# Optimization experiments

Measured on AMD Instinct MI355X. Metric: run time of the kernel, lower is better.

## Reference

```python
"""Hybrid bidirectional encoder trunk, two layers, applied with shared weights to two request batches.

Inputs: x_prompt (BATCH, SEQ, D_MODEL), x_sample (DEC_BATCH, DEC_SEQ, D_MODEL), plus per-layer weights.
Outputs: (y_prompt (BATCH, SEQ, D_MODEL), y_sample (DEC_BATCH, DEC_SEQ, D_MODEL)).
Even layers: one combined input projection split into bidirectional gated linear attention (GLA, chunked,
low-rank decay gates, 4 heads) and FNet Fourier mixing (4 channel groups), concatenated into one output projection.
Odd layers: grouped-query softmax attention with QK RMS-norm and 2-D axial rotary positions, 128-query blocks.
Every layer is followed by a SwiGLU FFN; all sub-layers are pre-RMSNorm residual.
"""
import jax, jax.numpy as jnp
from jax import lax
import numpy as np

D_MODEL = 1024
BATCH = 8
SEQ = 4096
DEPTH = 2
DEC_BATCH = 8
DEC_SEQ = 2048

GRID_W = 64
NORM_EPS = 1e-6
GLA_HEADS = 4
GLA_DK = 64
GLA_DV = 128
GLA_RANK = 16
GLA_GATE_NORM = 16.0
GLA_CHUNK = 64
FNET_GROUPS = 4
FNET_GW = 128
ATTN_HEADS = 8
KV_HEADS = 2
HEAD_DIM = 128
ROPE_THETA = 10000.0
Q_BLOCK = 128
FFN_HIDDEN = -(-8 * D_MODEL // (3 * 256)) * 256
AB_IN = 2 * GLA_HEADS * GLA_DK + 2 * GLA_HEADS * GLA_DV + 2 * GLA_RANK + FNET_GROUPS * FNET_GW
AB_OUT = GLA_HEADS * GLA_DV + FNET_GROUPS * FNET_GW
C_IN = (ATTN_HEADS + 2 * KV_HEADS) * HEAD_DIM


def rms_norm(x, gain):
    xf = x.astype(jnp.float32)
    y = xf * lax.rsqrt(jnp.mean(xf * xf, axis=-1, keepdims=True) + NORM_EPS)
    return (y * gain.astype(jnp.float32)).astype(x.dtype)


def gla_direction(q, k, v, g):
    b_, s_, h_, dk = q.shape
    dv = v.shape[-1]
    n = s_ // GLA_CHUNK
    qc = q.reshape(b_, n, GLA_CHUNK, h_, dk)
    kc = k.reshape(b_, n, GLA_CHUNK, h_, dk)
    vc = v.reshape(b_, n, GLA_CHUNK, h_, dv)
    gc = g.reshape(b_, n, GLA_CHUNK, h_, dk)
    bcum = jnp.cumsum(gc, axis=2)
    q_in = qc * jnp.exp(bcum)
    k_in = kc * jnp.exp(-bcum)
    lower = jnp.tril(jnp.ones((GLA_CHUNK, GLA_CHUNK), dtype=bool))
    att = jnp.where(lower, jnp.einsum('bnihd,bnjhd->bnhij', q_in, k_in), 0.0)
    o_intra = jnp.einsum('bnhij,bnjhe->bnihe', att, vc)
    b_last = bcum[:, :, -1]
    d_state = jnp.einsum('bnjhd,bnjhe->bnhde', kc * jnp.exp(b_last[:, :, None] - bcum), vc)

    def step(state, inp):
        ds, dec = inp
        return dec[..., None] * state + ds, state

    init = jnp.zeros((b_, h_, dk, dv), jnp.float32)
    _, s_prev = lax.scan(step, init, (jnp.moveaxis(d_state, 1, 0), jnp.moveaxis(jnp.exp(b_last), 1, 0)))
    s_prev = jnp.moveaxis(s_prev, 0, 1)
    o_inter = jnp.einsum('bnihd,bnhde->bnihe', q_in, s_prev)
    return (o_intra + o_inter).reshape(b_, s_, h_, dv)


def ab_mixer(x, norm_g, w_in, up_f, bias_f, up_b, bias_b, out_g, w_out):
    b_, s_, _ = x.shape
    f32 = jnp.float32
    h = rms_norm(x, norm_g)
    sizes = [GLA_HEADS * GLA_DK, GLA_HEADS * GLA_DK, GLA_HEADS * GLA_DV, GLA_HEADS * GLA_DV, GLA_RANK, GLA_RANK]
    cuts = [int(c) for c in np.cumsum(sizes)]
    q, k, v, r, lf, lb, f = jnp.split(h @ w_in, cuts, axis=-1)
    q = q.astype(f32).reshape(b_, s_, GLA_HEADS, GLA_DK) * (GLA_DK ** -0.5)
    k = k.astype(f32).reshape(b_, s_, GLA_HEADS, GLA_DK)
    v = v.astype(f32).reshape(b_, s_, GLA_HEADS, GLA_DV)
    g_f = (jax.nn.log_sigmoid(lf.astype(f32) @ up_f.astype(f32) + bias_f.astype(f32)) / GLA_GATE_NORM).reshape(b_, s_, GLA_HEADS, GLA_DK)
    g_b = (jax.nn.log_sigmoid(lb.astype(f32) @ up_b.astype(f32) + bias_b.astype(f32)) / GLA_GATE_NORM).reshape(b_, s_, GLA_HEADS, GLA_DK)
    o_f = gla_direction(q, k, v, g_f)
    o_b = jnp.flip(gla_direction(jnp.flip(q, 1), jnp.flip(k, 1), jnp.flip(v, 1), jnp.flip(g_b, 1)), 1)
    o = rms_norm(o_f + o_b, out_g).reshape(b_, s_, GLA_HEADS * GLA_DV) * jax.nn.silu(r.astype(f32))
    fg = f.astype(f32).reshape(b_, s_, FNET_GROUPS, FNET_GW)
    fo = jnp.real(jnp.fft.fft2(fg, axes=(1, 3), norm='ortho')).reshape(b_, s_, FNET_GROUPS * FNET_GW)
    mixed = jnp.concatenate([o, fo], axis=-1).astype(x.dtype) @ w_out
    return x + mixed


def axial_angles(s_):
    rows = s_ // GRID_W
    row_idx = jnp.repeat(jnp.arange(rows), GRID_W).astype(jnp.float32)
    col_idx = jnp.tile(jnp.arange(GRID_W), rows).astype(jnp.float32)
    half = HEAD_DIM // 2
    inv = ROPE_THETA ** (-jnp.arange(0, half, 2, dtype=jnp.float32) / half)
    return row_idx[:, None] * inv[None, :], col_idx[:, None] * inv[None, :]


def rope_rotate(x, ang):
    m = ang.shape[-1]
    x1, x2 = x[..., :m], x[..., m:]
    c = jnp.cos(ang)[:, None, :]
    s = jnp.sin(ang)[:, None, :]
    return jnp.concatenate([x1 * c - x2 * s, x2 * c + x1 * s], axis=-1)


def apply_axial_rope(x, ang_row, ang_col):
    half = HEAD_DIM // 2
    xf = x.astype(jnp.float32)
    out = jnp.concatenate([rope_rotate(xf[..., :half], ang_row), rope_rotate(xf[..., half:], ang_col)], axis=-1)
    return out.astype(x.dtype)


def c_mixer(x, norm_g, w_in, qn_g, kn_g, w_out):
    b_, s_, _ = x.shape
    h = rms_norm(x, norm_g)
    q, k, v = jnp.split(h @ w_in, [ATTN_HEADS * HEAD_DIM, (ATTN_HEADS + KV_HEADS) * HEAD_DIM], axis=-1)
    q = rms_norm(q.reshape(b_, s_, ATTN_HEADS, HEAD_DIM), qn_g)
    k = rms_norm(k.reshape(b_, s_, KV_HEADS, HEAD_DIM), kn_g)
    v = v.reshape(b_, s_, KV_HEADS, HEAD_DIM)
    ang_row, ang_col = axial_angles(s_)
    q = apply_axial_rope(q, ang_row, ang_col)
    k = apply_axial_rope(k, ang_row, ang_col)
    group = ATTN_HEADS // KV_HEADS
    nblk = s_ // Q_BLOCK
    qb = jnp.moveaxis(q.reshape(b_, nblk, Q_BLOCK, KV_HEADS, group, HEAD_DIM), 1, 0)
    scale = HEAD_DIM ** -0.5

    def block(qblk):
        sc = jnp.einsum('bqkgd,bskd->bkgqs', qblk, k).astype(jnp.float32) * scale
        pr = jax.nn.softmax(sc, axis=-1).astype(v.dtype)
        return jnp.einsum('bkgqs,bskd->bqkgd', pr, v)

    o = lax.map(block, qb)
    o = jnp.moveaxis(o, 0, 1).reshape(b_, s_, ATTN_HEADS * HEAD_DIM)
    return x + o @ w_out


def swiglu_ffn(x, norm_g, w_gate, w_up, w_down):
    h = rms_norm(x, norm_g)
    return x + (jax.nn.silu(h @ w_gate) * (h @ w_up)) @ w_down


def trunk(x, ab_norm, ab_w_in, gla_up_f, gla_bias_f, gla_up_b, gla_bias_b, gla_out_norm, ab_w_out,
          c_norm, c_w_in, c_q_norm, c_k_norm, c_w_out, ffn_norm, ffn_w_gate, ffn_w_up, ffn_w_down):
    for i in range(DEPTH):
        j = i // 2
        if i % 2 == 0:
            x = ab_mixer(x, ab_norm[j], ab_w_in[j], gla_up_f[j], gla_bias_f[j], gla_up_b[j], gla_bias_b[j],
                         gla_out_norm[j], ab_w_out[j])
        else:
            x = c_mixer(x, c_norm[j], c_w_in[j], c_q_norm[j], c_k_norm[j], c_w_out[j])
        x = swiglu_ffn(x, ffn_norm[i], ffn_w_gate[i], ffn_w_up[i], ffn_w_down[i])
    return x


def setup_inputs(seed: int = 0) -> dict:
    key = jax.random.key(seed)
    ks = jax.random.split(key, 24)
    ne = (DEPTH + 1) // 2
    no = DEPTH // 2
    f32 = jnp.float32

    def nrm(k, shape, scale):
        return jax.random.normal(k, shape, f32) * scale

    def gain(k, shape):
        return 1.0 + 0.01 * jax.random.normal(k, shape, f32)

    return {
        'x_prompt': nrm(ks[0], (BATCH, SEQ, D_MODEL), 1.0),
        'x_sample': nrm(ks[1], (DEC_BATCH, DEC_SEQ, D_MODEL), 1.0),
        'ab_norm': gain(ks[2], (ne, D_MODEL)),
        'ab_w_in': nrm(ks[3], (ne, D_MODEL, AB_IN), D_MODEL ** -0.5),
        'gla_up_f': nrm(ks[4], (ne, GLA_RANK, GLA_HEADS * GLA_DK), GLA_RANK ** -0.5),
        'gla_bias_f': nrm(ks[5], (ne, GLA_HEADS * GLA_DK), 0.1),
        'gla_up_b': nrm(ks[6], (ne, GLA_RANK, GLA_HEADS * GLA_DK), GLA_RANK ** -0.5),
        'gla_bias_b': nrm(ks[7], (ne, GLA_HEADS * GLA_DK), 0.1),
        'gla_out_norm': gain(ks[8], (ne, GLA_DV)),
        'ab_w_out': nrm(ks[9], (ne, AB_OUT, D_MODEL), AB_OUT ** -0.5),
        'c_norm': gain(ks[10], (no, D_MODEL)),
        'c_w_in': nrm(ks[11], (no, D_MODEL, C_IN), D_MODEL ** -0.5),
        'c_q_norm': gain(ks[12], (no, HEAD_DIM)),
        'c_k_norm': gain(ks[13], (no, HEAD_DIM)),
        'c_w_out': nrm(ks[14], (no, ATTN_HEADS * HEAD_DIM, D_MODEL), (ATTN_HEADS * HEAD_DIM) ** -0.5),
        'ffn_norm': gain(ks[15], (DEPTH, D_MODEL)),
        'ffn_w_gate': nrm(ks[16], (DEPTH, D_MODEL, FFN_HIDDEN), D_MODEL ** -0.5),
        'ffn_w_up': nrm(ks[17], (DEPTH, D_MODEL, FFN_HIDDEN), D_MODEL ** -0.5),
        'ffn_w_down': nrm(ks[18], (DEPTH, FFN_HIDDEN, D_MODEL), FFN_HIDDEN ** -0.5),
    }


def reference(x_prompt, x_sample, ab_norm, ab_w_in, gla_up_f, gla_bias_f, gla_up_b, gla_bias_b, gla_out_norm,
              ab_w_out, c_norm, c_w_in, c_q_norm, c_k_norm, c_w_out, ffn_norm, ffn_w_gate, ffn_w_up, ffn_w_down):
    y_prompt = trunk(x_prompt, ab_norm, ab_w_in, gla_up_f, gla_bias_f, gla_up_b, gla_bias_b, gla_out_norm, ab_w_out,
                     c_norm, c_w_in, c_q_norm, c_k_norm, c_w_out, ffn_norm, ffn_w_gate, ffn_w_up, ffn_w_down)
    y_sample = trunk(x_sample, ab_norm, ab_w_in, gla_up_f, gla_bias_f, gla_up_b, gla_bias_b, gla_out_norm, ab_w_out,
                     c_norm, c_w_in, c_q_norm, c_k_norm, c_w_out, ffn_norm, ffn_w_gate, ffn_w_up, ffn_w_down)
    return (y_prompt, y_sample)
```

## Files before the change

kernel.hip:

```cpp
#include <hip/hip_runtime.h>
#include <hip/hip_cooperative_groups.h>
#include <cstdio>
#include <cstdint>
namespace cg = cooperative_groups;
#define DEVI __device__ __forceinline__
namespace pg8 {
#define PG8_LAS __attribute__((address_space(3)))
typedef unsigned short bf16_t;
typedef short bf16x8 __attribute__((ext_vector_type(8)));
typedef float f32x4 __attribute__((ext_vector_type(4)));
typedef unsigned u32x4 __attribute__((ext_vector_type(4)));
constexpr int BM = 256, BK = 64, HALF = 128, HTB = HALF * BK * 2  , STAGE_BYTES = 8 * HTB, NXCD = 8, WGM = 8;

__host__ __device__ __forceinline__ int lds_byte(int r, int c) { const int st = (r >> 4) * 2 + (c >> 5), rr = r & 15, cc = c & 31, ob = rr * 64 + cc * 2; return st * 1024 + (ob ^ (((ob >> 9) & 1) << 5)); }
__host__ __device__ __forceinline__ void stage_rc(int b, int& R, int& C) { const int st = b / 1024, sb = b % 1024, swz = sb ^ (((sb >> 9) & 1) << 5); R = (st >> 1) * 16 + swz / 64; C = (st & 1) * 32 + (swz % 64) / 2; }
__host__ __device__ __forceinline__ int perm32(int rho) { const int n = rho >> 4, i = rho & 15; return 8 * (i >> 2) + 4 * n + (i & 3); }

struct Unit { int pm, pn; };
struct Gemm { const bf16_t* A; const bf16_t* Bt; int M, N, K; };

struct StaticOrder {
    int nM, nN, nwg, G, c;
    __host__ __device__ void init(int M, int N, int G_, int c_) { nM = M / BM; nN = N / BM; nwg = nM * nN; G = G_; c = c_; }
    __host__ __device__ bool next(int i, Unit& u) const {
        const long L = (long)i * G + c; if (L >= nwg) return false;
        int wgid = (int)L; { const int q = nwg / NXCD, r = nwg % NXCD, xcd = wgid % NXCD, off = wgid / NXCD; wgid = (xcd < r ? xcd * (q + 1) : r * (q + 1) + (xcd - r) * q) + off; }
        const int nig = WGM * nN, gid = wgid / nig, fm = gid * WGM, gsz = (nM - fm) < WGM ? (nM - fm) : WGM;
        u.pm = fm + ((wgid % nig) % gsz); u.pn = (wgid % nig) / gsz; return true;
    }
    __device__ __forceinline__ void a_ready(const Unit&) const {}
    __device__ __forceinline__ void done(const Unit&) const {}
};

__device__ __forceinline__ unsigned cvt_pk_bf16(float lo, float hi) { unsigned r; asm volatile("v_cvt_pk_bf16_f32 %0, %1, %2" : "=v"(r) : "v"(lo), "v"(hi)); return r; }
template <class Epi, class Sched, bool ALIGN_EPI = false, bool SP2 = false>
__device__ __forceinline__ void gemm_phase(PG8_LAS unsigned char* lds, const Gemm g, const Sched& S, const Epi& E) {
    int tid_ = threadIdx.x; asm volatile("" : "+v"(tid_));
    const int tid = tid_, wid = __builtin_amdgcn_readfirstlane(tid >> 6), lane = tid & 63, wr = wid >> 2, wc = wid & 3, fr = lane & 15, fq = lane >> 4;
    const int K = g.K, nt = K / BK;
    unsigned voffA[2], voffB[2];
#pragma unroll
    for (int i = 0; i < 2; ++i) { int R, C; stage_rc(tid * 16 + i * 8192, R, C); const int Rb = Epi::PERM ? ((R & ~31) + perm32(R & 31)) : R;
        voffA[i] = (unsigned)(R * K + C) * 2u; voffB[i] = (unsigned)(Rb * K + C) * 2u; }
    const size_t kstep = (size_t)(BK * 2);
    const size_t hstep = (size_t)HALF * K * 2;
    const size_t tstep = 2 * hstep;
    const unsigned ldsw = (unsigned)wid * 1024u;
    const int aoff = lds_byte(wr * 64 + fr, fq * 8), boff = lds_byte(wc * 32 + fr, fq * 8);
#define PG8_SA(b, h) (((b) * 2 + (h)) * HTB)
#define PG8_SB(b, h) ((4 + (b) * 2 + (h)) * HTB)
#define PG8_STAGE(bufoff, gbase, voff) do { _Pragma("unroll") for (int _i = 0; _i < 2; ++_i) \
        __builtin_amdgcn_global_load_lds((const unsigned*)((const char*)(gbase) + (voff)[_i]), (PG8_LAS unsigned*)(lds + (bufoff) + ldsw + _i * 8192), 16, 0, 0); } while (0)
#define PG8_LDA(dst, b, h) do { _Pragma("unroll") for (int m = 0; m < 4; ++m) _Pragma("unroll") for (int k = 0; k < 2; ++k) dst[m][k] = *(const PG8_LAS bf16x8*)(lds + PG8_SA(b, h) + aoff + m * 2048 + k * 1024); } while (0)
#define PG8_LDB(dst, b, h) do { _Pragma("unroll") for (int n = 0; n < 2; ++n) _Pragma("unroll") for (int k = 0; k < 2; ++k) dst[n][k] = *(const PG8_LAS bf16x8*)(lds + PG8_SB(b, h) + boff + n * 2048 + k * 1024); } while (0)
#define PG8_MMA(ai, bj, At, Bt) do { __builtin_amdgcn_s_setprio(1); _Pragma("unroll") for (int m = 0; m < 4; ++m) _Pragma("unroll") for (int n = 0; n < 2; ++n) _Pragma("unroll") for (int k = 0; k < 2; ++k) \
        acc[ai][bj][m][n] = __builtin_amdgcn_mfma_f32_16x16x32_bf16(Bt[n][k], At[m][k], acc[ai][bj][m][n], 0, 0, 0); __builtin_amdgcn_s_setprio(0); } while (0)
#define PG8_WAIT_V(n) asm volatile("s_waitcnt vmcnt(" #n ")" ::: "memory")
#define PG8_WAIT_L(n) asm volatile("s_waitcnt lgkmcnt(" #n ")" ::: "memory")
#define PG8_BAR __builtin_amdgcn_s_barrier()
#define PG8_SCHED __builtin_amdgcn_sched_barrier(0)
    Unit cur, nxt; int ui = 0;
    if (!S.next(0, cur)) return;
    f32x4 acc[2][2][4][2];
#pragma unroll
    for (int a = 0; a < 2; ++a)
#pragma unroll
        for (int b = 0; b < 2; ++b)
#pragma unroll
            for (int m = 0; m < 4; ++m)
#pragma unroll
                for (int n = 0; n < 2; ++n) acc[a][b][m][n] = (f32x4){0.f, 0.f, 0.f, 0.f};
    bf16x8 At[4][2], B0[2][2], B1[2][2];
    const char* cA = (const char*)g.A + (size_t)cur.pm * tstep; const char* cB = (const char*)g.Bt + (size_t)cur.pn * tstep;
    S.a_ready(cur);
    if constexpr (SP2) {
        PG8_STAGE(PG8_SB(0, 0), cB, voffB); PG8_STAGE(PG8_SB(0, 1), cB + hstep, voffB); PG8_STAGE(PG8_SA(0, 0), cA, voffA); PG8_STAGE(PG8_SA(0, 1), cA + hstep, voffA);
        if (wr == 1) PG8_BAR;
        PG8_WAIT_V(2); PG8_BAR;
        PG8_STAGE(PG8_SB(1, 0), cB + kstep, voffB); PG8_STAGE(PG8_SA(1, 0), cA + kstep, voffA); PG8_STAGE(PG8_SB(1, 1), cB + hstep + kstep, voffB);
        PG8_WAIT_V(6); PG8_BAR;
    } else {
        PG8_STAGE(PG8_SB(0, 0), cB, voffB); PG8_STAGE(PG8_SA(0, 0), cA, voffA); PG8_STAGE(PG8_SB(0, 1), cB + hstep, voffB); PG8_STAGE(PG8_SA(0, 1), cA + hstep, voffA);
        if (wr == 1) PG8_BAR;
        PG8_WAIT_V(4); PG8_BAR;
        PG8_STAGE(PG8_SB(1, 0), cB + kstep, voffB); PG8_STAGE(PG8_SA(1, 0), cA + kstep, voffA); PG8_STAGE(PG8_SB(1, 1), cB + hstep + kstep, voffB);
        PG8_WAIT_V(6); PG8_BAR;
    }
    for (;;) {
        const bool has_next = S.next(ui + 1, nxt);
        const char* nA = has_next ? (const char*)g.A + (size_t)nxt.pm * tstep : cA; const char* nB = has_next ? (const char*)g.Bt + (size_t)nxt.pn * tstep : cB;
        for (int t = 0; t < nt; t += 2) {
            const bool last = (t == nt - 2);
            const char* a1 = cA + (size_t)(t + 1) * kstep;
            const char* a2 = last ? nA : cA + (size_t)(t + 2) * kstep; const char* b2 = last ? nB : cB + (size_t)(t + 2) * kstep;
            const char* a3 = a2 + kstep; const char* b3 = b2 + kstep;
            if (last && has_next) S.a_ready(nxt);
            if constexpr (SP2) {
            PG8_LDB(B0, 0, 0); PG8_LDB(B1, 0, 1); PG8_SCHED; PG8_LDA(At, 0, 0); PG8_STAGE(PG8_SA(1, 1), a1 + hstep, voffA);
            PG8_WAIT_V(8); PG8_WAIT_L(0); PG8_BAR; PG8_MMA(0, 0, At, B0); PG8_MMA(0, 1, At, B1); PG8_BAR; PG8_SCHED;
            PG8_LDA(At, 0, 1); PG8_STAGE(PG8_SB(0, 0), b2, voffB); PG8_STAGE(PG8_SB(0, 1), b2 + hstep, voffB); PG8_STAGE(PG8_SA(0, 0), a2, voffA);
            PG8_WAIT_V(8); PG8_WAIT_L(0); PG8_BAR; PG8_MMA(1, 0, At, B0); PG8_MMA(1, 1, At, B1); PG8_BAR; PG8_SCHED;
            PG8_LDB(B0, 1, 0); PG8_LDB(B1, 1, 1); PG8_SCHED; PG8_LDA(At, 1, 0); PG8_STAGE(PG8_SA(0, 1), a2 + hstep, voffA);
            PG8_WAIT_V(8); PG8_WAIT_L(0); PG8_BAR; PG8_MMA(0, 0, At, B0); PG8_MMA(0, 1, At, B1); PG8_BAR; PG8_SCHED;
            PG8_LDA(At, 1, 1); PG8_STAGE(PG8_SB(1, 0), b3, voffB); PG8_STAGE(PG8_SB(1, 1), b3 + hstep, voffB); PG8_STAGE(PG8_SA(1, 0), a3, voffA);
            PG8_WAIT_V(8); PG8_WAIT_L(0); PG8_BAR; PG8_MMA(1, 0, At, B0); PG8_MMA(1, 1, At, B1); PG8_BAR; PG8_SCHED;
            } else {
            PG8_LDB(B0, 0, 0); PG8_SCHED; PG8_LDA(At, 0, 0); PG8_STAGE(PG8_SA(1, 1), a1 + hstep, voffA);
            PG8_WAIT_L(8); PG8_BAR; PG8_WAIT_L(0); PG8_MMA(0, 0, At, B0); PG8_BAR; PG8_SCHED;
            PG8_LDB(B1, 0, 1); PG8_STAGE(PG8_SB(0, 0), b2, voffB);
            PG8_BAR; PG8_WAIT_L(0); PG8_MMA(0, 1, At, B1); PG8_BAR;
            PG8_LDA(At, 0, 1); PG8_STAGE(PG8_SA(0, 0), a2, voffA);
            PG8_BAR; PG8_WAIT_L(0); PG8_MMA(1, 0, At, B0); PG8_BAR; PG8_SCHED;
            PG8_STAGE(PG8_SB(0, 1), b2 + hstep, voffB);
            PG8_WAIT_V(6); PG8_BAR; PG8_MMA(1, 1, At, B1); PG8_BAR;
            PG8_LDB(B0, 1, 0); PG8_SCHED; PG8_LDA(At, 1, 0); PG8_STAGE(PG8_SA(0, 1), a2 + hstep, voffA);
            PG8_WAIT_L(8); PG8_BAR; PG8_WAIT_L(0); PG8_MMA(0, 0, At, B0); PG8_BAR; PG8_SCHED;
            PG8_LDB(B1, 1, 1); PG8_STAGE(PG8_SB(1, 0), b3, voffB);
            PG8_BAR; PG8_WAIT_L(0); PG8_MMA(0, 1, At, B1); PG8_BAR;
            PG8_LDA(At, 1, 1); PG8_STAGE(PG8_SA(1, 0), a3, voffA);
            PG8_BAR; PG8_WAIT_L(0); PG8_MMA(1, 0, At, B0); PG8_BAR; PG8_SCHED;
            PG8_STAGE(PG8_SB(1, 1), b3 + hstep, voffB);
            PG8_WAIT_V(6); PG8_BAR; PG8_MMA(1, 1, At, B1); PG8_BAR;
            }
        }
        if constexpr (ALIGN_EPI) { if (wr == 0) PG8_BAR; }
        if constexpr (!Epi::AFTER_DRAIN) { E(acc, cur, wr, wc, fr, fq); S.done(cur); }
        if (!has_next) break;
#pragma unroll
        for (int a = 0; a < 2; ++a)
#pragma unroll
            for (int b = 0; b < 2; ++b)
#pragma unroll
                for (int m = 0; m < 4; ++m)
#pragma unroll
                    for (int n = 0; n < 2; ++n) acc[a][b][m][n] = (f32x4){0.f, 0.f, 0.f, 0.f};
        cur = nxt; cA = nA; cB = nB; ++ui;
        if constexpr (ALIGN_EPI) { if (wr == 1) PG8_BAR; }
    }
    PG8_WAIT_V(0);
    if constexpr (!ALIGN_EPI) { if (wr == 0) PG8_BAR; }
    PG8_BAR;
    if constexpr (Epi::AFTER_DRAIN) { E.fused(acc, cur, wr, wc, fr, fq, lds, wid, lane); S.done(cur); }
#undef PG8_SA
#undef PG8_SB
#undef PG8_STAGE
#undef PG8_LDA
#undef PG8_LDB
#undef PG8_MMA
#undef PG8_WAIT_V
#undef PG8_WAIT_L
#undef PG8_BAR
#undef PG8_SCHED
}
}

typedef unsigned short bf16_t;
typedef short bf16x8 __attribute__((ext_vector_type(8)));
typedef float f32x4 __attribute__((ext_vector_type(4)));
typedef float f32x16 __attribute__((ext_vector_type(16)));
typedef unsigned u32x4 __attribute__((ext_vector_type(4)));
typedef unsigned u32x2 __attribute__((ext_vector_type(2)));
typedef float f32x2_t __attribute__((ext_vector_type(2)));
typedef __bf16 bf16x2_t __attribute__((ext_vector_type(2)));

constexpr int TP = 32768, TS = 16384, TT = TP + TS, DM = 1024, FFH = 2816, SP = 4096, SS = 2048;
constexpr float EPS = 1e-6f;
constexpr size_t MiB = 1u << 20;
constexpr size_t WS_CTL = 0, CTL_BYTES = 64 * 1024;
constexpr size_t WS_ROPE = 1 * MiB;
constexpr size_t WS_W_AB1 = 2 * MiB;
constexpr size_t WS_W_FT = 6 * MiB;
constexpr size_t WS_W_ABO = 8 * MiB;
constexpr size_t WS_W_GU0 = 10 * MiB;
constexpr size_t WS_W_D0 = 21 * MiB;
constexpr size_t WS_W_QKV = 27 * MiB;
constexpr size_t WS_W_CO = 30 * MiB;
constexpr size_t WS_W_GU1 = 32 * MiB;
constexpr size_t WS_W_D1 = 43 * MiB;
constexpr size_t WS_DEC = 49 * MiB;
constexpr size_t WS_DS4 = 51 * MiB;
constexpr size_t WS_DS2 = 115 * MiB;
constexpr size_t WS_H = 131 * MiB;
constexpr size_t WS_BIG = 227 * MiB;
constexpr size_t WS_QKVR = WS_BIG;
constexpr size_t WS_G = WS_BIG + 144 * MiB;
constexpr size_t WS_FOLDF = WS_BIG;
constexpr size_t WS_FOLDG = WS_BIG + 4 * MiB;
constexpr size_t WS_ACT = WS_BIG;
constexpr size_t WS_Q = WS_BIG, WS_K = WS_BIG + 96 * MiB, WS_V = WS_BIG + 120 * MiB, WS_AO = WS_BIG + 144 * MiB;
constexpr size_t WS_END = WS_BIG + 264 * MiB;
constexpr size_t OUT_YTP = 0, OUT_YTS = 64 * MiB, OUT_DST = 96 * MiB;

DEVI float bf2f(bf16_t x) { return __uint_as_float(((unsigned)x) << 16); }
DEVI unsigned pk2(float lo, float hi) { f32x2_t v = {lo, hi}; bf16x2_t b = __builtin_convertvector(v, bf16x2_t); return __builtin_bit_cast(unsigned, b); }
DEVI bf16_t f2bf(float f) { return (bf16_t)(pk2(f, 0.f) & 0xffffu); }
DEVI u32x4 pk8(f32x4 a, f32x4 b) { u32x4 w; w.x = pk2(a[0], a[1]); w.y = pk2(a[2], a[3]); w.z = pk2(b[0], b[1]); w.w = pk2(b[2], b[3]); return w; }
DEVI float wave_sum(float v) {
#pragma unroll
    for (int o = 1; o < 64; o <<= 1) v += __shfl_xor(v, o);
    return v;
}
DEVI float logsig(float z) { return fminf(z, 0.f) - log1pf(__expf(-fabsf(z))); }
DEVI float silu(float z) { return z / (1.f + __expf(-z)); }

enum { EM_AB1, EM_AB1T, EM_FNETP, EM_FNETS, EM_RESIN, EM_RES, EM_GLU, EM_QKV };
template <int MODE> struct Epi {
    static constexpr bool PERM = true, AFTER_DRAIN = false;
    bf16_t* O0; bf16_t* O1; bf16_t* O2; float* F0; const float* X0; const float* X1; const float* B0; const float* B1;
    DEVI void operator()(const f32x4 (&acc)[2][2][4][2], const pg8::Unit& u, int wr, int wc, int fr, int fq) const {
        const int rbase = u.pm * 256 + wr * 64 + fr, cb = wc * 32 + 8 * fq;
#pragma unroll
        for (int ai = 0; ai < 2; ++ai)
#pragma unroll
            for (int m = 0; m < 4; ++m) {
                const int row = rbase + ai * 128 + m * 16;
                if constexpr (MODE == EM_GLU) {
                    const f32x4 g0 = acc[ai][0][m][0], g1 = acc[ai][0][m][1], u0 = acc[ai][1][m][0], u1 = acc[ai][1][m][1];
                    f32x4 a, b;
#pragma unroll
                    for (int j = 0; j < 4; ++j) { a[j] = silu(g0[j]) * u0[j]; b[j] = silu(g1[j]) * u1[j]; }
                    *(u32x4*)(O0 + (size_t)row * FFH + u.pn * 128 + cb) = pk8(a, b);
                } else {
#pragma unroll
                    for (int bj = 0; bj < 2; ++bj) {
                        const f32x4 v0 = acc[ai][bj][m][0], v1 = acc[ai][bj][m][1];
                        const int c = bj * 128 + cb;
                        if constexpr (MODE == EM_AB1) {
                            if (u.pn < 6) { *(u32x4*)(O0 + (size_t)row * 1536 + u.pn * 256 + c) = pk8(v0, v1); }
                            else { const int dir = u.pn - 6; const float* bias = dir ? B1 : B0;
                                const f32x4 b0 = *(const f32x4*)(bias + c), b1 = *(const f32x4*)(bias + c + 4);
                                f32x4 a, b;
#pragma unroll
                                for (int j = 0; j < 4; ++j) { a[j] = logsig(v0[j] + b0[j]) * 0.0625f; b[j] = logsig(v1[j] + b1[j]) * 0.0625f; }
                                float* gp = F0 + (size_t)row * 512 + dir * 256 + c; *(f32x4*)gp = a; *(f32x4*)(gp + 4) = b; }
                        } else if constexpr (MODE == EM_AB1T) {
                            const int cc = row, t0 = u.pn * 256;
                            bf16_t* dst;
                            if (t0 < TP) { const int b = t0 >> 12, s = (t0 & 4095) + c; dst = O0 + ((size_t)(b * 512 + (cc & 511)) * 8192 + (cc >> 9) * 4096 + s); }
                            else { const int tt = t0 - TP, b = tt >> 11, s = (tt & 2047) + c; dst = O1 + ((size_t)(b * 512 + (cc & 511)) * 4096 + (cc >> 9) * 2048 + s); }
                            *(u32x4*)dst = pk8(v0, v1);
                        } else if constexpr (MODE == EM_FNETP) {
                            const int tok = (u.pn >> 1) * 4096 + row;
                            *(u32x4*)(O0 + (size_t)tok * 1024 + 512 + (u.pn & 1) * 256 + c) = pk8(v0, v1);
                        } else if constexpr (MODE == EM_FNETS) {
                            const int tok = TP + (u.pn >> 1) * 2048 + row;
                            *(u32x4*)(O0 + (size_t)tok * 1024 + 512 + (u.pn & 1) * 256 + c) = pk8(v0, v1);
                        } else if constexpr (MODE == EM_RESIN) {
                            const float* xp = (row < TP ? X0 + (size_t)row * 1024 : X1 + (size_t)(row - TP) * 1024) + u.pn * 256 + c;
                            float* op = F0 + (size_t)row * 1024 + u.pn * 256 + c;
                            const f32x4 x0 = *(const f32x4*)xp, x1 = *(const f32x4*)(xp + 4);
                            *(f32x4*)op = x0 + v0; *(f32x4*)(op + 4) = x1 + v1;
                        } else if constexpr (MODE == EM_RES) {
                            float* op = F0 + (size_t)row * 1024 + u.pn * 256 + c;
                            const f32x4 x0 = *(const f32x4*)op, x1 = *(const f32x4*)(op + 4);
                            *(f32x4*)op = x0 + v0; *(f32x4*)(op + 4) = x1 + v1;
                        } else if constexpr (MODE == EM_QKV) {
                            bf16_t* dst;
                            if (u.pn < 4) dst = O0 + (size_t)row * 1024 + u.pn * 256 + c;
                            else if (u.pn == 4) dst = O1 + (size_t)row * 256 + c;
                            else dst = O2 + (size_t)row * 256 + c;
                            *(u32x4*)dst = pk8(v0, v1);
                        }
                    }
                }
            }
    }
};

DEVI void p_fold(const float* win, const float* upf, const float* upb, float* FF, float* FG, float* tab, int gw, int NGW, int lane) {
    if (threadIdx.x < 128) tab[threadIdx.x] = cospif((float)threadIdx.x * (1.f / 64.f));
    __syncthreads();
    for (int it = gw; it < 1024 * 16; it += NGW) {
        const int k = it >> 4, cb = it & 15, cc = cb * 64 + lane, part = cc >> 9, g = (cc >> 7) & 3, l = cc & 127;
        const float* wr = win + (size_t)k * 2080 + 1568 + g * 128;
        const int sh = part ? 96 : 0;
        float acc = 0.f;
#pragma unroll 8
        for (int w = 0; w < 128; ++w) acc += wr[w] * tab[(w * l + sh) & 127];
        FF[(size_t)k * 1024 + cc] = acc;
    }
    for (int it = gw; it < 1024 * 8; it += NGW) {
        const int k = it >> 3, nb = it & 7, n = nb * 64 + lane, dir = n >> 8, nn = n & 255;
        const float* wr = win + (size_t)k * 2080 + 1536 + dir * 16;
        const float* up = dir ? upb : upf;
        float acc = 0.f;
#pragma unroll
        for (int r = 0; r < 16; ++r) acc += wr[r] * up[r * 256 + nn];
        FG[(size_t)k * 512 + n] = acc;
    }
    __syncthreads();
}
DEVI void p_dft(bf16_t* DS, int S, int logS, int gt, int NGT) {
    const int lri = logS - 2;
    const long total = (long)S << lri;
    const float nrm = rsqrtf((float)S * 128.f), xs = 2.f / (float)S;
    for (long it = gt; it < total; it += NGT) {
        const int k = (int)(it >> lri), c8 = (int)(it & ((1 << lri) - 1)), col0 = c8 * 8, part = col0 >= S, s0 = col0 - part * S;
        float v[8];
#pragma unroll
        for (int j = 0; j < 8; ++j) { const int idx = (k * (s0 + j)) & (S - 1); const float x = (float)idx * xs; v[j] = (part ? -sinpif(x) : cospif(x)) * nrm; }
        u32x4 w; w.x = pk2(v[0], v[1]); w.y = pk2(v[2], v[3]); w.z = pk2(v[4], v[5]); w.w = pk2(v[6], v[7]);
        *(u32x4*)(DS + (size_t)k * (2 * S) + col0) = w;
    }
}
DEVI void p_norm(const float* src0, const float* src1, const float* gain, bf16_t* H, int gw, int NGW, int lane) {
    f32x4 gv[4];
#pragma unroll
    for (int j = 0; j < 4; ++j) gv[j] = *((const f32x4*)gain + lane + 64 * j);
    for (int m = gw; m < TT; m += NGW) {
        const f32x4* xr = (const f32x4*)(m < TP ? src0 + (size_t)m * DM : src1 + (size_t)(m - TP) * DM) + lane;
        f32x4 v[4]; float s = 0.f;
#pragma unroll
        for (int j = 0; j < 4; ++j) { v[j] = xr[64 * j]; s += (v[j].x * v[j].x + v[j].y * v[j].y) + (v[j].z * v[j].z + v[j].w * v[j].w); }
        const float rstd = rsqrtf(wave_sum(s) * (1.f / DM) + EPS);
        u32x2* o8 = (u32x2*)(H + (size_t)m * DM) + lane;
#pragma unroll
        for (int j = 0; j < 4; ++j) { u32x2 w; w.x = pk2(v[j].x * rstd * gv[j].x, v[j].y * rstd * gv[j].y); w.y = pk2(v[j].z * rstd * gv[j].z, v[j].w * rstd * gv[j].w); o8[64 * j] = w; }
    }
}
DEVI void tr_item(const float* W, int ld, int col0, bf16_t* WT, int Kd, int drow0, float scale, float* scr, int k0, int n0, int lane) {
#pragma unroll 8
    for (int i = 0; i < 32; ++i) { const int kk = 2 * i + (lane >> 5); scr[kk * 33 + (lane & 31)] = W[(size_t)(k0 + kk) * ld + col0 + n0 + (lane & 31)]; }
    asm volatile("s_waitcnt lgkmcnt(0)" ::: "memory");
    const int c = lane & 7;
#pragma unroll
    for (int j = 0; j < 4; ++j) { const int n = (lane >> 3) + 8 * j; const float* s = scr + (8 * c) * 33 + n;
        u32x4 o; o.x = pk2(s[0] * scale, s[33] * scale); o.y = pk2(s[66] * scale, s[99] * scale); o.z = pk2(s[132] * scale, s[165] * scale); o.w = pk2(s[198] * scale, s[231] * scale);
        *(u32x4*)(WT + (size_t)(drow0 + n) * Kd + k0 + 8 * c) = o; }
    asm volatile("s_waitcnt lgkmcnt(0)" ::: "memory");
}
template <int MAP> DEVI bool tr_mat(int& r, const float* W, int ld, int col0, int K, int ncols, bf16_t* WT, int drow, float scale, float* scr, int lane) {
    const int nblk = ncols >> 5, cnt = (K >> 6) * nblk;
    if (r >= cnt) { r -= cnt; return false; }
    const int kb = r / nblk, nb = r - kb * nblk, n0 = nb * 32;
    int d0 = drow + n0;
    if (MAP == 1) d0 = (n0 >> 7) * 256 + (n0 & 127);
    if (MAP == 2) d0 = (n0 >> 7) * 256 + 128 + (n0 & 127);
    tr_item(W, ld, col0, WT, K, d0, scale, scr, kb * 64, n0, lane);
    return true;
}

constexpr int GP = 144;
constexpr int L_QF = 0, L_QB = 9216, L_KF = 18432, L_KB = 27648, L_VT = 36864, L_ATF = 55296, L_ATB = 64512, L_SPF = 73728, L_SPB = 92160, L_SEG = 110592;
constexpr int L_KDF = 0, L_KDB = 9216;
DEVI int crow(int r, int hi) { return (r & 3) + 8 * (r >> 2) + 4 * hi; }
DEVI bf16x8 ldf(const unsigned char* base, int row, int ks, int hi) { return *(const bf16x8*)(base + row * GP + ks * 32 + hi * 16); }

DEVI void gla_prefix(const float* G, int tok0, int h, float* SEG, int tid, float (&bF)[8], float (&bB)[8], float& totF, float& totB) {
    const int d = tid & 63, sg = tid >> 6;
    float gf[8], gb[8];
#pragma unroll
    for (int i = 0; i < 8; ++i) { const float* p = G + (size_t)(tok0 + 8 * sg + i) * 512 + h * 64 + d; gf[i] = p[0]; gb[i] = p[256]; }
    bF[0] = gf[0];
#pragma unroll
    for (int i = 1; i < 8; ++i) bF[i] = bF[i - 1] + gf[i];
    bB[7] = gb[7];
#pragma unroll
    for (int i = 6; i >= 0; --i) bB[i] = bB[i + 1] + gb[i];
    SEG[sg * 64 + d] = bF[7]; SEG[512 + sg * 64 + d] = bB[0];
    __syncthreads();
    float offF = 0.f, offB = 0.f; totF = 0.f; totB = 0.f;
#pragma unroll
    for (int s = 0; s < 8; ++s) { const float a = SEG[s * 64 + d], b = SEG[512 + s * 64 + d]; totF += a; totB += b; if (s < sg) offF += a; if (s > sg) offB += b; }
#pragma unroll
    for (int i = 0; i < 8; ++i) { bF[i] += offF; bB[i] += offB; }
}
DEVI void gla_stage_vt(const bf16_t* QKVR, int tok0, int h, unsigned char* VT, int tid) {
    const int e = tid & 127, s4 = tid >> 7;
    unsigned w[8];
#pragma unroll
    for (int i = 0; i < 8; ++i) {
        const unsigned lo = QKVR[(size_t)(tok0 + 16 * s4 + 2 * i) * 1536 + 512 + h * 128 + e], hi = QKVR[(size_t)(tok0 + 16 * s4 + 2 * i + 1) * 1536 + 512 + h * 128 + e];
        w[i] = lo | (hi << 16); }
    u32x4 a = {w[0], w[1], w[2], w[3]}, b = {w[4], w[5], w[6], w[7]};
    *(u32x4*)(VT + e * GP + s4 * 32) = a; *(u32x4*)(VT + e * GP + s4 * 32 + 16) = b;
}
DEVI void gla_a_item(int item, const bf16_t* QKVR, const float* G, bf16_t* DST, float* DEC, unsigned char* lds, int tid, int wave, int lane) {
    const int n = item >> 2, h = item & 3, tok0 = n * 64, d = tid & 63, sg = tid >> 6;
    float bF[8], bB[8], totF, totB;
    gla_prefix(G, tok0, h, (float*)(lds + L_SEG), tid, bF, bB, totF, totB);
    float kf[8], kb[8];
#pragma unroll
    for (int i = 0; i < 8; ++i) { const float kk = bf2f(QKVR[(size_t)(tok0 + 8 * sg + i) * 1536 + 256 + h * 64 + d]); kf[i] = kk * __expf(totF - bF[i]); kb[i] = kk * __expf(totB - bB[i]); }
    { u32x4 a = {pk2(kf[0], kf[1]), pk2(kf[2], kf[3]), pk2(kf[4], kf[5]), pk2(kf[6], kf[7])}, b = {pk2(kb[0], kb[1]), pk2(kb[2], kb[3]), pk2(kb[4], kb[5]), pk2(kb[6], kb[7])};
      *(u32x4*)(lds + L_KDF + d * GP + sg * 16) = a; *(u32x4*)(lds + L_KDB + d * GP + sg * 16) = b; }
    if (sg == 0) { DEC[(size_t)(item * 2) * 64 + d] = __expf(totF); DEC[(size_t)(item * 2 + 1) * 64 + d] = __expf(totB); }
    gla_stage_vt(QKVR, tok0, h, lds + L_VT, tid);
    __syncthreads();
    { const int dir = wave >> 2, et = wave & 3, r32 = lane & 31, hi = lane >> 5;
      const unsigned char* KD = lds + (dir ? L_KDB : L_KDF);
      f32x16 c0 = {}, c1 = {};
#pragma unroll
      for (int ks = 0; ks < 4; ++ks) { const bf16x8 b = ldf(lds + L_VT, 32 * et + r32, ks, hi), a0 = ldf(KD, r32, ks, hi), a1 = ldf(KD, 32 + r32, ks, hi);
          c0 = __builtin_amdgcn_mfma_f32_32x32x16_bf16(a0, b, c0, 0, 0, 0); c1 = __builtin_amdgcn_mfma_f32_32x32x16_bf16(a1, b, c1, 0, 0, 0); }
      bf16_t* dst = DST + (size_t)(item * 2 + dir) * 8192 + (32 * et + r32) * 64 + 4 * hi;
#pragma unroll
      for (int q = 0; q < 4; ++q) { u32x2 w0 = {pk2(c0[4 * q], c0[4 * q + 1]), pk2(c0[4 * q + 2], c0[4 * q + 3])}, w1 = {pk2(c1[4 * q], c1[4 * q + 1]), pk2(c1[4 * q + 2], c1[4 * q + 3])};
          *(u32x2*)(dst + 8 * q) = w0; *(u32x2*)(dst + 32 + 8 * q) = w1; } }
    __syncthreads();
}
DEVI void p_scan(bf16_t* DST, const float* DEC, int gt) {
    const int combo = gt >> 10, el = gt & 1023, e = el >> 3, d0 = (el & 7) * 8;
    const int seq = combo >> 3, h = (combo >> 1) & 3, dir = combo & 1;
    const int nch = seq < 8 ? 64 : 32, n0 = seq < 8 ? seq * 64 : 512 + (seq - 8) * 32;
    float S[8];
#pragma unroll
    for (int j = 0; j < 8; ++j) S[j] = 0.f;
    for (int st0 = 0; st0 < nch; st0 += 4) {
        u32x4 ds[4]; f32x4 dc0[4], dc1[4];
#pragma unroll
        for (int u = 0; u < 4; ++u) { const int n = dir ? nch - 1 - (st0 + u) : st0 + u; const size_t item = (size_t)((n0 + n) * 4 + h) * 2 + dir;
            ds[u] = *(const u32x4*)(DST + item * 8192 + e * 64 + d0); dc0[u] = *(const f32x4*)(DEC + item * 64 + d0); dc1[u] = *(const f32x4*)(DEC + item * 64 + d0 + 4); }
#pragma unroll
        for (int u = 0; u < 4; ++u) { const int n = dir ? nch - 1 - (st0 + u) : st0 + u; const size_t item = (size_t)((n0 + n) * 4 + h) * 2 + dir;
            u32x4 w = {pk2(S[0], S[1]), pk2(S[2], S[3]), pk2(S[4], S[5]), pk2(S[6], S[7])};
            *(u32x4*)(DST + item * 8192 + e * 64 + d0) = w;
            S[0] = dc0[u][0] * S[0] + __uint_as_float(ds[u][0] << 16); S[1] = dc0[u][1] * S[1] + __uint_as_float(ds[u][0] & 0xffff0000u);
            S[2] = dc0[u][2] * S[2] + __uint_as_float(ds[u][1] << 16); S[3] = dc0[u][3] * S[3] + __uint_as_float(ds[u][1] & 0xffff0000u);
            S[4] = dc1[u][0] * S[4] + __uint_as_float(ds[u][2] << 16); S[5] = dc1[u][1] * S[5] + __uint_as_float(ds[u][2] & 0xffff0000u);
            S[6] = dc1[u][2] * S[6] + __uint_as_float(ds[u][3] << 16); S[7] = dc1[u][3] * S[7] + __uint_as_float(ds[u][3] & 0xffff0000u); }
    }
}
DEVI void gla_c_item(int item, const bf16_t* QKVR, const float* G, const bf16_t* DST, const float* outg, bf16_t* MIX, unsigned char* lds, int tid, int wave, int lane) {
    const int n = item >> 2, h = item & 3, tok0 = n * 64, d = tid & 63, sg = tid >> 6, r32 = lane & 31, hi = lane >> 5;
    float bF[8], bB[8], totF, totB;
    gla_prefix(G, tok0, h, (float*)(lds + L_SEG), tid, bF, bB, totF, totB);
    bf16_t* QF = (bf16_t*)(lds + L_QF); bf16_t* QB = (bf16_t*)(lds + L_QB); bf16_t* KF = (bf16_t*)(lds + L_KF); bf16_t* KB = (bf16_t*)(lds + L_KB);
#pragma unroll
    for (int i = 0; i < 8; ++i) { const bf16_t* tr = QKVR + (size_t)(tok0 + 8 * sg + i) * 1536 + h * 64 + d; const float qv = bf2f(tr[0]), kv = bf2f(tr[256]);
        const int o = (8 * sg + i) * (GP / 2) + d;
        QF[o] = f2bf(qv * __expf(bF[i])); KF[o] = f2bf(kv * __expf(-bF[i])); QB[o] = f2bf(qv * __expf(bB[i])); KB[o] = f2bf(kv * __expf(-bB[i])); }
    gla_stage_vt(QKVR, tok0, h, lds + L_VT, tid);
#pragma unroll
    for (int p = 0; p < 2; ++p) { const int row = (tid >> 3) + 64 * p, c = tid & 7;
        *(u32x4*)(lds + L_SPF + row * GP + c * 16) = *(const u32x4*)(DST + (size_t)(item * 2) * 8192 + row * 64 + c * 8);
        *(u32x4*)(lds + L_SPB + row * GP + c * 16) = *(const u32x4*)(DST + (size_t)(item * 2 + 1) * 8192 + row * 64 + c * 8); }
    __syncthreads();
    { const int dir = wave >> 2, it = (wave >> 1) & 1, jt = wave & 1;
      const unsigned char* Qd = lds + (dir ? L_QB : L_QF); const unsigned char* Kd = lds + (dir ? L_KB : L_KF);
      f32x16 c = {};
#pragma unroll
      for (int ks = 0; ks < 4; ++ks) c = __builtin_amdgcn_mfma_f32_32x32x16_bf16(ldf(Qd, 32 * it + r32, ks, hi), ldf(Kd, 32 * jt + r32, ks, hi), c, 0, 0, 0);
      bf16_t* AT = (bf16_t*)(lds + (dir ? L_ATB : L_ATF));
      const int j = 32 * jt + r32;
#pragma unroll
      for (int r = 0; r < 16; ++r) { const int i = 32 * it + crow(r, hi); const bool keep = dir ? (j >= i) : (j <= i); AT[i * (GP / 2) + j] = f2bf(keep ? c[r] : 0.f); } }
    __syncthreads();
    { const int it = wave >> 2, et = wave & 3;
      f32x16 o = {};
#pragma unroll
      for (int dir = 0; dir < 2; ++dir) {
          const unsigned char* AT = lds + (dir ? L_ATB : L_ATF); const unsigned char* Qd = lds + (dir ? L_QB : L_QF); const unsigned char* SPd = lds + (dir ? L_SPB : L_SPF);
#pragma unroll
          for (int ks = 0; ks < 4; ++ks) o = __builtin_amdgcn_mfma_f32_32x32x16_bf16(ldf(AT, 32 * it + r32, ks, hi), ldf(lds + L_VT, 32 * et + r32, ks, hi), o, 0, 0, 0);
#pragma unroll
          for (int ks = 0; ks < 4; ++ks) o = __builtin_amdgcn_mfma_f32_32x32x16_bf16(ldf(Qd, 32 * it + r32, ks, hi), ldf(SPd, 32 * et + r32, ks, hi), o, 0, 0, 0); }
      __syncthreads();
      float* OB = (float*)lds;
#pragma unroll
      for (int r = 0; r < 16; ++r) OB[(32 * it + crow(r, hi)) * 132 + 32 * et + r32] = o[r]; }
    __syncthreads();
    { const int i = tid >> 3, s8 = tid & 7; const float* OB = (const float*)lds + i * 132 + 16 * s8;
      f32x4 v[4]; float ss = 0.f;
#pragma unroll
      for (int q = 0; q < 4; ++q) { v[q] = *(const f32x4*)(OB + 4 * q); ss += (v[q].x * v[q].x + v[q].y * v[q].y) + (v[q].z * v[q].z + v[q].w * v[q].w); }
      ss += __shfl_xor(ss, 1); ss += __shfl_xor(ss, 2); ss += __shfl_xor(ss, 4);
      const float rstd = rsqrtf(ss * (1.f / 128.f) + EPS);
      const int tok = tok0 + i;
      const u32x4 r0 = *(const u32x4*)(QKVR + (size_t)tok * 1536 + 1024 + h * 128 + 16 * s8), r1 = *(const u32x4*)(QKVR + (size_t)tok * 1536 + 1024 + h * 128 + 16 * s8 + 8);
      float y[16];
#pragma unroll
      for (int q = 0; q < 4; ++q) { const f32x4 g = *(const f32x4*)(outg + 16 * s8 + 4 * q);
          const unsigned w0 = q < 2 ? r0[2 * q] : r1[2 * (q - 2)], w1 = q < 2 ? r0[2 * q + 1] : r1[2 * (q - 2) + 1];
          y[4 * q + 0] = v[q].x * rstd * g.x * silu(__uint_as_float(w0 << 16)); y[4 * q + 1] = v[q].y * rstd * g.y * silu(__uint_as_float(w0 & 0xffff0000u));
          y[4 * q + 2] = v[q].z * rstd * g.z * silu(__uint_as_float(w1 << 16)); y[4 * q + 3] = v[q].w * rstd * g.w * silu(__uint_as_float(w1 & 0xffff0000u)); }
      u32x4 a = {pk2(y[0], y[1]), pk2(y[2], y[3]), pk2(y[4], y[5]), pk2(y[6], y[7])}, b = {pk2(y[8], y[9]), pk2(y[10], y[11]), pk2(y[12], y[13]), pk2(y[14], y[15])};
      bf16_t* mp = MIX + (size_t)tok * 1024 + h * 128 + 16 * s8;
      *(u32x4*)mp = a; *(u32x4*)(mp + 8) = b; }
    __syncthreads();
}

DEVI void p_qkrope(bf16_t* Q, bf16_t* K, const float* qg, const float* kg, const float2* rope, int gw, int NGW, int lane) {
    const int i = lane & 31, hh = lane >> 5;
    float gq[4], gk[4];
#pragma unroll
    for (int j = 0; j < 4; ++j) { gq[j] = qg[32 * j + i]; gk[j] = kg[32 * j + i]; }
    for (int t = gw; t < TT; t += NGW) {
        const int s = t < TP ? (t & 4095) : ((t - TP) & 2047);
        const float2 rr = rope[(s >> 6) * 32 + i], rc = rope[(s & 63) * 32 + i];
#pragma unroll
        for (int p = 0; p < 5; ++p) {
            const int slot = 2 * p + hh;
            bf16_t* base = slot < 8 ? Q + (size_t)t * 1024 + slot * 128 : K + (size_t)t * 256 + (slot - 8) * 128;
            float x[4]; float ss = 0.f;
#pragma unroll
            for (int j = 0; j < 4; ++j) { x[j] = bf2f(base[32 * j + i]); ss += x[j] * x[j]; }
            ss += __shfl_xor(ss, 1); ss += __shfl_xor(ss, 2); ss += __shfl_xor(ss, 4); ss += __shfl_xor(ss, 8); ss += __shfl_xor(ss, 16);
            const float rstd = rsqrtf(ss * (1.f / 128.f) + EPS);
#pragma unroll
            for (int j = 0; j < 4; ++j) x[j] *= rstd * (slot < 8 ? gq[j] : gk[j]);
            base[i] = f2bf(x[0] * rr.x - x[1] * rr.y); base[32 + i] = f2bf(x[1] * rr.x + x[0] * rr.y);
            base[64 + i] = f2bf(x[2] * rc.x - x[3] * rc.y); base[96 + i] = f2bf(x[3] * rc.x + x[2] * rc.y);
        }
    }
}
namespace attn {
using bf16 = unsigned short;
constexpr int   D = 128, NW = 8, QBLK = 32, KVBLK = 64;
constexpr float SCALE = 0.088388347648318440f;
constexpr float THR = 8.f;
constexpr int SDEPTH = 2;
constexpr int LDQ = 1024, LDK = 256, LDO = 1024;
constexpr size_t SHM_V = KVBLK * D * 2, SHM_K = KVBLK * D * 2, SHM_ATTN = 2 * SHM_V + 2 * SHM_K + NW * 64 * 4;
using bf16x8 = __attribute__((ext_vector_type(8))) short;
using s16x4  = __attribute__((ext_vector_type(4))) short;
using f32x16 = __attribute__((ext_vector_type(16))) float;
using f32x8  = __attribute__((ext_vector_type(8))) float;
using u32x4  = __attribute__((ext_vector_type(4))) unsigned;
#define KSWZ(row, colB) ((row) * 256 + ((colB) ^ (((row) & 7) << 4)))
#define SBAR() __builtin_amdgcn_sched_barrier(0)
__device__ __forceinline__ int crow(int r, int hi) { return (r & 3) + 8 * (r >> 2) + 4 * hi; }
__device__ __forceinline__ unsigned cvtpk(float lo, float hi) {
  unsigned r; asm volatile("v_cvt_pk_bf16_f32 %0, %1, %2" : "=v"(r) : "v"(lo), "v"(hi)); return r;
}
template <typename TIn> struct Stage;
template <> struct Stage<bf16>  { using T = bf16x8;
  __device__ static __forceinline__ T ld8(const bf16* p) { return *reinterpret_cast<const bf16x8*>(p); }
  __device__ static __forceinline__ bf16x8 tobf(T x) { return x; } };
template <> struct Stage<float> { using T = f32x8;
  __device__ static __forceinline__ T ld8(const float* p) { return *reinterpret_cast<const f32x8*>(p); }
  __device__ static __forceinline__ bf16x8 tobf(T x) {
    u32x4 w = {cvtpk(x[0], x[1]), cvtpk(x[2], x[3]), cvtpk(x[4], x[5]), cvtpk(x[6], x[7])}; return *reinterpret_cast<bf16x8*>(&w); } };

__device__ __forceinline__ void partialSM(f32x16& p0, f32x16& p1, float& m_reg, float& mn, float& alpha) {
  constexpr float C = SCALE * 1.4426950408889634f;
  float pmax = p0[0]; for (int r = 1; r < 16; ++r) pmax = fmaxf(pmax, p0[r]); for (int r = 0; r < 16; ++r) pmax = fmaxf(pmax, p1[r]);
  { auto rr = __builtin_amdgcn_permlane32_swap(__float_as_uint(pmax), __float_as_uint(pmax), false, false);
    pmax = fmaxf(__uint_as_float(rr[0]), __uint_as_float(rr[1])); }
  if (__builtin_expect(__all(pmax - m_reg <= THR / SCALE), 1)) { mn = m_reg; alpha = 1.f; }
  else { mn = fmaxf(m_reg, pmax); alpha = __builtin_amdgcn_exp2f((m_reg - mn) * C); m_reg = mn; }
  float mnC = -mn * C;
  for (int r = 0; r < 16; ++r) p0[r] = fmaf(p0[r], C, mnC); for (int r = 0; r < 16; ++r) p1[r] = fmaf(p1[r], C, mnC);
  for (int r = 0; r < 16; ++r) p0[r] = __builtin_amdgcn_exp2f(p0[r]);
}
__device__ __forceinline__ void finishSM(f32x16& p0, f32x16& p1, float alpha, float& l_reg, bf16x8& pa0, bf16x8& pa1, bf16x8& pa2, bf16x8& pa3) {
  for (int r = 0; r < 16; ++r) p1[r] = __builtin_amdgcn_exp2f(p1[r]);
  float ps = 0; for (int r = 0; r < 16; ++r) ps += p0[r]; for (int r = 0; r < 16; ++r) ps += p1[r];
  { auto rr = __builtin_amdgcn_permlane32_swap(__float_as_uint(ps), __float_as_uint(ps), false, false);
    ps = __uint_as_float(rr[0]) + __uint_as_float(rr[1]); }
  l_reg = l_reg * alpha + ps;
#define PK4(P, BASE, OUT) do { unsigned a0 = cvtpk(P[BASE + 0], P[BASE + 1]), a1 = cvtpk(P[BASE + 2], P[BASE + 3]);   \
    unsigned b0 = cvtpk(P[BASE + 4], P[BASE + 5]), b1 = cvtpk(P[BASE + 6], P[BASE + 7]);                              \
    auto r0 = __builtin_amdgcn_permlane32_swap(a0, b0, false, false); auto r1 = __builtin_amdgcn_permlane32_swap(a1, b1, false, false); \
    u32x4 w = {r0[0], r1[0], r0[1], r1[1]}; OUT = *reinterpret_cast<bf16x8*>(&w); } while (0)
  PK4(p0, 0, pa0); PK4(p0, 8, pa1); PK4(p1, 0, pa2); PK4(p1, 8, pa3);
#undef PK4
}
__device__ __forceinline__ void qkt(f32x16& p0, f32x16& p1, const bf16* Ks, const bf16x8* qr, int r32, int hi) {
  p0 = f32x16{}; p1 = f32x16{};
  for (int d0 = 0; d0 < 8; ++d0) { int cb = (d0 * 16 + hi * 8) * 2;
    bf16x8 b0 = *reinterpret_cast<const bf16x8*>((const char*)Ks + KSWZ(r32, cb));
    bf16x8 b1 = *reinterpret_cast<const bf16x8*>((const char*)Ks + KSWZ(32 + r32, cb));
    p0 = __builtin_amdgcn_mfma_f32_32x32x16_bf16(b0, qr[d0], p0, 0, 0, 0);
    p1 = __builtin_amdgcn_mfma_f32_32x32x16_bf16(b1, qr[d0], p1, 0, 0, 0); }
}
__device__ __forceinline__ int v_st(int k, int c) { const int kk = (k & ~0xC) | ((k & 4) << 1) | ((k & 8) >> 1); return ((kk >> 3) * 4 + (c >> 5)) * 512 + ((kk & 7) * 32 + (c & 31)) * 2; }
__device__ __forceinline__ int v_rd_base(int lane) { return ((lane & 3) << 3) | (((lane >> 2) & 3) << 6) | (((lane >> 4) & 1) << 5) | (((lane >> 5) & 1) << 8); }
constexpr int v_rd_off(int d0, int ks, int half) { return d0 * 512 + ks * 4096 + half * 2048; }
template <int OFF> __device__ __forceinline__ s16x4 tr_read(int vb) {
  s16x4 r; asm volatile("ds_read_b64_tr_b16 %0, %1 offset:%2" : "=&v"(r) : "v"(vb), "i"(OFF) : "memory"); return r;
}
template <int D0> __device__ __forceinline__ void pv_one(f32x16& od, int vb, bf16x8 pa0, bf16x8 pa1, bf16x8 pa2, bf16x8 pa3) {
  const s16x4 l0 = tr_read<v_rd_off(D0, 0, 0)>(vb), h0 = tr_read<v_rd_off(D0, 0, 1)>(vb), l1 = tr_read<v_rd_off(D0, 1, 0)>(vb), h1 = tr_read<v_rd_off(D0, 1, 1)>(vb);
  const s16x4 l2 = tr_read<v_rd_off(D0, 2, 0)>(vb), h2 = tr_read<v_rd_off(D0, 2, 1)>(vb), l3 = tr_read<v_rd_off(D0, 3, 0)>(vb), h3 = tr_read<v_rd_off(D0, 3, 1)>(vb);
  asm volatile("s_waitcnt lgkmcnt(0)" ::: "memory"); SBAR();
#define PK(L, H) (bf16x8){L[0], L[1], L[2], L[3], H[0], H[1], H[2], H[3]}
  od = __builtin_amdgcn_mfma_f32_32x32x16_bf16(pa0, PK(l0, h0), od, 0, 0, 0);
  od = __builtin_amdgcn_mfma_f32_32x32x16_bf16(pa1, PK(l1, h1), od, 0, 0, 0);
  od = __builtin_amdgcn_mfma_f32_32x32x16_bf16(pa2, PK(l2, h2), od, 0, 0, 0);
  od = __builtin_amdgcn_mfma_f32_32x32x16_bf16(pa3, PK(l3, h3), od, 0, 0, 0);
#undef PK
}
__device__ __forceinline__ void pv_d0(f32x16* o, int vb, bf16x8 pa0, bf16x8 pa1, bf16x8 pa2, bf16x8 pa3) {
  pv_one<0>(o[0], vb, pa0, pa1, pa2, pa3); pv_one<1>(o[1], vb, pa0, pa1, pa2, pa3); pv_one<2>(o[2], vb, pa0, pa1, pa2, pa3); pv_one<3>(o[3], vb, pa0, pa1, pa2, pa3);
}

template <typename TQ>
__device__ __forceinline__ void attn_dense_body(const TQ* __restrict__ Qb, const bf16* __restrict__ Kh, const bf16* __restrict__ Vh,
                                                bf16* __restrict__ Ob, int seq, char* lds) {
  using St = Stage<bf16>; using SQ = Stage<TQ>;
  const int tid = threadIdx.x, wid = __builtin_amdgcn_readfirstlane(tid >> 6), lane = tid & 63, r32 = lane & 31, hi = lane >> 5;
  bf16* V_lds = (bf16*)lds; bf16* K_lds = (bf16*)(lds + 2 * SHM_V);
  float* ws = (float*)(lds + 2 * SHM_V + 2 * SHM_K) + wid * 64; float* li_l = ws; float* al_l = ws + 32;
  float m_reg = -1e30f, l_reg = 0; f32x16 o[4] = {}; bf16x8 qr[8];
  const TQ* Qw = Qb + (long)(wid * QBLK + r32) * LDQ + hi * 8;
#pragma unroll
  for (int d0 = 0; d0 < 8; ++d0) qr[d0] = SQ::tobf(SQ::ld8(Qw + d0 * 16));
  const int sr = tid >> 4, sc = (tid & 15) * 8, vst0 = v_st(sr, sc), vst1 = v_st(32 + sr, sc);
  const int vb0 = (int)(uintptr_t)V_lds + v_rd_base(lane);
  struct { typename St::T vs0, vs1, ks0, ks1; } sr_[SDEPTH];
#define SLOAD(i, k0) do { sr_[i].vs0 = St::ld8(&Vh[(long)((k0) + sr) * LDK + sc]); sr_[i].vs1 = St::ld8(&Vh[(long)((k0) + 32 + sr) * LDK + sc]); \
    sr_[i].ks0 = St::ld8(&Kh[(long)((k0) + sr) * LDK + sc]); sr_[i].ks1 = St::ld8(&Kh[(long)((k0) + 32 + sr) * LDK + sc]); } while (0)
#define SWRITE(b, i) do { *(bf16x8*)((char*)V_lds + (b) * SHM_V + vst0) = St::tobf(sr_[i].vs0);          \
    *(bf16x8*)((char*)V_lds + (b) * SHM_V + vst1) = St::tobf(sr_[i].vs1); int kc = sc * 2;               \
    *(bf16x8*)((char*)K_lds + (b) * SHM_K + KSWZ(sr, kc)) = St::tobf(sr_[i].ks0);                       \
    *(bf16x8*)((char*)K_lds + (b) * SHM_K + KSWZ(32 + sr, kc)) = St::tobf(sr_[i].ks1); } while (0)
#define SWAIT() do { if constexpr (SDEPTH == 2) asm volatile("s_waitcnt vmcnt(4)" ::: "memory"); else asm volatile("s_waitcnt vmcnt(0)" ::: "memory"); } while (0)
#define RESC(a) do { if (__any((a) < 1.f)) { if (hi == 0) al_l[r32] = (a); asm volatile("s_waitcnt lgkmcnt(0)" ::: "memory"); \
    for (int d = 0; d < 4; ++d) for (int r = 0; r < 16; ++r) o[d][r] *= al_l[crow(r, hi)]; } } while (0)
  f32x16 pA0, pA1, pB0, pB1; float mnA, mnB, alA, alB; bf16x8 pa0, pa1, pa2, pa3; const int NT = seq / KVBLK;
  constexpr int SE = 0, SO = SDEPTH - 1;
  SLOAD(SE, 0); asm volatile("s_waitcnt vmcnt(0)" ::: "memory"); SWRITE(0, SE); __syncthreads();
  qkt(pA0, pA1, K_lds, qr, r32, hi); partialSM(pA0, pA1, m_reg, mnA, alA);
  SLOAD(SO, KVBLK); if constexpr (SDEPTH == 2) { if (2 < NT) SLOAD(SE, 2 * KVBLK); }
  SWAIT(); SWRITE(1, SO); __syncthreads();
  for (int j = 1; j + 1 < NT; j += 2) {
    SBAR(); qkt(pB0, pB1, (bf16*)((char*)K_lds + SHM_K), qr, r32, hi);
    finishSM(pA0, pA1, alA, l_reg, pa0, pa1, pa2, pa3); SBAR();
    SLOAD(SO, (j + SDEPTH) * KVBLK); SBAR();
    pv_d0(o, vb0, pa0, pa1, pa2, pa3); partialSM(pB0, pB1, m_reg, mnB, alB);
    __syncthreads(); SWAIT(); SWRITE(0, SE);
    RESC(alB); __syncthreads();
    SBAR(); qkt(pA0, pA1, K_lds, qr, r32, hi);
    finishSM(pB0, pB1, alB, l_reg, pa0, pa1, pa2, pa3); SBAR();
    if (SDEPTH == 1 || j + 3 < NT) SLOAD(SE, (j + 1 + SDEPTH) * KVBLK); SBAR();
    pv_d0(o, vb0 + (int)SHM_V, pa0, pa1, pa2, pa3); partialSM(pA0, pA1, m_reg, mnA, alA);
    __syncthreads(); SWAIT(); SWRITE(1, SO);
    RESC(alA); __syncthreads();
  }
  SBAR(); qkt(pB0, pB1, (bf16*)((char*)K_lds + SHM_K), qr, r32, hi);
  finishSM(pA0, pA1, alA, l_reg, pa0, pa1, pa2, pa3); SBAR();
  pv_d0(o, vb0, pa0, pa1, pa2, pa3); partialSM(pB0, pB1, m_reg, mnB, alB);
  __syncthreads(); RESC(alB);
  finishSM(pB0, pB1, alB, l_reg, pa0, pa1, pa2, pa3); SBAR();
  pv_d0(o, vb0 + (int)SHM_V, pa0, pa1, pa2, pa3);
  if (hi == 0) li_l[r32] = l_reg; asm volatile("s_waitcnt lgkmcnt(0)" ::: "memory");
  float rli[16];
#pragma unroll
  for (int r = 0; r < 16; ++r) rli[r] = __builtin_amdgcn_rcpf(li_l[crow(r, hi)]);
  bf16* Ow = Ob + (long)(wid * QBLK) * LDO;
#pragma unroll
  for (int r = 0; r < 16; ++r) { int orow = crow(r, hi);
    for (int d0 = 0; d0 < 4; ++d0) Ow[(long)orow * LDO + d0 * 32 + r32] = (bf16)(cvtpk(o[d0][r] * rli[r], 0.f) & 0xffffu); }
#undef SLOAD
#undef SWRITE
#undef SWAIT
#undef RESC
}

#undef KSWZ
#undef SBAR
}

constexpr int LDS_BYTES = 135168;
struct Args { const float* in[19]; float* out; unsigned char* ws; };
#define LAS3 __attribute__((address_space(3)))

#define RLX_AGENT __ATOMIC_RELAXED, __HIP_MEMORY_SCOPE_AGENT
#define XB_TMO      128
#define XB_XCNT(j)  (256  + 64 * (j))
#define XB_XSUB(j)  (1280 + 64 * (j))
#define XB_XGEN(j)  (2304 + 64 * (j))
#define XB_TOP      3328
#define XB_TOPGEN   3392
#define XCD_BAR_WORDS 3456
#define XB_SPIN_CAP (1u << 18)

__device__ __forceinline__ unsigned xb_ld(unsigned* p)              { return __hip_atomic_load(p, __ATOMIC_RELAXED, __HIP_MEMORY_SCOPE_AGENT); }
__device__ __forceinline__ unsigned xb_add(unsigned* p, unsigned v) { return __hip_atomic_fetch_add(p, v, __ATOMIC_RELAXED, __HIP_MEMORY_SCOPE_AGENT); }
__device__ __forceinline__ unsigned xb_xcc_id() { return (unsigned)__builtin_amdgcn_s_getreg((3 << 11) | 20) & 0xFu; }
#define XB_SPIN(cond, bar) do { unsigned _sp = 0; while (cond) { __builtin_amdgcn_s_sleep(1); \
    if ((++_sp & 255u) == 0u) { if (xb_ld(&(bar)[XB_TMO])) break; if (_sp > XB_SPIN_CAP) { atomicAdd(&(bar)[XB_TMO], 1u); break; } } } } while (0)

struct XcdBarrier {
    unsigned* bar; unsigned x;
    volatile LAS3 unsigned* st;
};

__device__ __forceinline__ XcdBarrier xcd_barrier_post(unsigned* bar, volatile LAS3 unsigned* st) {
    XcdBarrier b; b.bar = bar; b.x = xb_xcc_id(); b.st = st;
    if (threadIdx.x == 0) (void)xb_add(&bar[XB_XCNT(b.x)], 1u);
    return b;
}
__device__ __forceinline__ void xcd_barrier_complete(unsigned* bar, unsigned x, unsigned& nloc, unsigned& nx) {
    const unsigned G = gridDim.x * gridDim.y * gridDim.z;
    unsigned sum, cnt, mine, sp = 0u;
    for (;;) {
        sum = 0u; cnt = 0u; mine = 0u;
#pragma unroll
        for (unsigned j = 0; j < 16; ++j) { const unsigned c = xb_ld(&bar[XB_XCNT(j)]); sum += c; cnt += (c > 0u) ? 1u : 0u; mine = (j == x) ? c : mine; }
        if (sum == G) break;
        __builtin_amdgcn_s_sleep(1);
        if ((++sp & 255u) == 0u) { if (xb_ld(&bar[XB_TMO])) break; if (sp > XB_SPIN_CAP) { atomicAdd(&bar[XB_TMO], 1u); break; } }
    }
    nloc = mine > 0u ? mine : 1u; nx = cnt > 0u ? cnt : 1u;
}

__device__ __forceinline__ void xcd_barrier(const XcdBarrier& b) {
    asm volatile("s_waitcnt vmcnt(0)" ::: "memory");
    __syncthreads();
    if (threadIdx.x == 0) {
        unsigned* bar = b.bar;
        __builtin_amdgcn_s_waitcnt(0);
        unsigned nloc = b.st[0], nx = b.st[1];
        if (nloc == 0u) { xcd_barrier_complete(bar, b.x, nloc, nx); b.st[0] = nloc; b.st[1] = nx; }
        const unsigned old = xb_add(&bar[XB_XSUB(b.x)], 1u);
        const unsigned gen = old / nloc;
        if (old + 1u == (gen + 1u) * nloc) {
            __builtin_amdgcn_fence(__ATOMIC_RELEASE, "agent");
            asm volatile("s_waitcnt vmcnt(0)" ::: "memory");
            const unsigned og = xb_add(&bar[XB_TOP], 1u);
            const unsigned tg = og / nx;
            if (og + 1u == (tg + 1u) * nx) xb_add(&bar[XB_TOPGEN], 1u);
            else XB_SPIN(xb_ld(&bar[XB_TOPGEN]) == tg, bar);
            __builtin_amdgcn_fence(__ATOMIC_ACQUIRE, "agent");
            xb_add(&bar[XB_XGEN(b.x)], 1u);
            asm volatile("s_waitcnt vmcnt(0)" ::: "memory");
        } else {
            XB_SPIN(xb_ld(&bar[XB_XGEN(b.x)]) == gen, bar);
            __builtin_amdgcn_fence(__ATOMIC_ACQUIRE, "agent");
            asm volatile("s_waitcnt vmcnt(0)" ::: "memory");
        }
    }
    __syncthreads();
}

constexpr int MISC_OFF = 131072;
constexpr int CW_BAR = 4096;
typedef const __attribute__((address_space(4))) Args* CArgsP;
#ifndef PHM
#define PHM 0xFFFFFFu
#endif
#ifndef PROBE_GLU
#define PROBE_GLU 0
#endif
#ifndef PROBE_ATTN
#define PROBE_ATTN 0
#endif
#define PH(b) ((PHM >> (b)) & 1u)
#define PHASE_VARS \
    CArgsP ap = (CArgsP)__builtin_amdgcn_kernarg_segment_ptr(); asm volatile("" : "+s"(ap)); \
    int tid = threadIdx.x; asm volatile("" : "+v"(tid)); \
    const int lane = tid & 63, wave = __builtin_amdgcn_readfirstlane(tid >> 6); \
    const int G = gridDim.x, bx = blockIdx.x, gw = bx * 8 + wave, NGW = G * 8, gt = bx * 512 + tid, NGT = G * 512; \
    unsigned char* ws = ap->ws; float* out = ap->out; bf16_t* H = (bf16_t*)(ws + WS_H); \
    (void)lane; (void)gw; (void)NGW; (void)gt; (void)NGT; (void)out; (void)H; (void)bx; (void)G;
#define GRID_SYNC_CG() cg::this_grid().sync()
#define GRID_SYNC() do { CArgsP ap_ = (CArgsP)__builtin_amdgcn_kernarg_segment_ptr(); asm volatile("" : "+s"(ap_)); \
    XcdBarrier b_; b_.bar = (unsigned*)(ap_->ws + WS_CTL) + CW_BAR; b_.x = xb_xcc_id(); b_.st = (volatile LAS3 unsigned*)(lds3 + MISC_OFF); xcd_barrier(b_); } while (0)

template <int LAYER> DEVI void ffn_block(LAS3 unsigned char* lds3) {
    { PHASE_VARS
      if (PH(17)) p_norm(out, out + (size_t)TP * DM, ap->in[15] + LAYER * 1024, H, gw, NGW, lane); }
    GRID_SYNC();
    { PHASE_VARS
      for (int rep_ = 0; rep_ < (PROBE_GLU ? 2 : 1); ++rep_) if (PH(18)) { pg8::Gemm g{H, (const bf16_t*)(ws + (LAYER ? WS_W_GU1 : WS_W_GU0)), TT, 2 * FFH, 1024}; pg8::StaticOrder S; S.init(TT, 2 * FFH, G, bx);
        Epi<EM_GLU> E{(bf16_t*)(ws + WS_ACT), nullptr, nullptr, nullptr, nullptr, nullptr, nullptr, nullptr};
        pg8::gemm_phase<Epi<EM_GLU>, pg8::StaticOrder, true, true>(lds3, g, S, E); } }
    GRID_SYNC();
    { PHASE_VARS
      if (PH(19)) { pg8::Gemm g{(const bf16_t*)(ws + WS_ACT), (const bf16_t*)(ws + (LAYER ? WS_W_D1 : WS_W_D0)), TT, 1024, FFH}; pg8::StaticOrder S; S.init(TT, 1024, G, bx);
        Epi<EM_RES> E{nullptr, nullptr, nullptr, out, nullptr, nullptr, nullptr, nullptr};
        pg8::gemm_phase<Epi<EM_RES>, pg8::StaticOrder, true, true>(lds3, g, S, E); } }
}

__global__ void __launch_bounds__(512, 2) mega_fwd(Args a_unused) {
    extern __shared__ __attribute__((aligned(16))) unsigned char lds[];
    LAS3 unsigned char* lds3 = (LAS3 unsigned char*)lds;
    { if (threadIdx.x < 32) ((LAS3 unsigned*)(lds3 + MISC_OFF))[threadIdx.x] = 0u;
      __syncthreads();
      CArgsP ap0 = (CArgsP)__builtin_amdgcn_kernarg_segment_ptr();
      (void)xcd_barrier_post((unsigned*)(ap0->ws + WS_CTL) + CW_BAR, (volatile LAS3 unsigned*)(lds3 + MISC_OFF)); }
    { PHASE_VARS
      if (PH(0)) p_fold(ap->in[3], ap->in[4], ap->in[6], (float*)(ws + WS_FOLDF), (float*)(ws + WS_FOLDG), (float*)lds, gw, NGW, lane);
      if (PH(1)) { p_dft((bf16_t*)(ws + WS_DS4), 4096, 12, gt, NGT); p_dft((bf16_t*)(ws + WS_DS2), 2048, 11, gt, NGT); }
      if (gt < 2048) { const int idx = gt >> 5, i = gt & 31; const float inv = powf(10000.f, -(float)(2 * i) * (1.f / 64.f)); const float ang = (float)idx * inv;
          ((float2*)(ws + WS_ROPE))[gt] = make_float2((float)cos((double)ang), (float)sin((double)ang)); }
      if (PH(2)) p_norm(ap->in[0], ap->in[1], ap->in[2], H, gw, NGW, lane); }
    GRID_SYNC_CG();
    { PHASE_VARS
      if (PH(3)) { float* scr = (float*)(lds + wave * 16384);
      const float* win = ap->in[3];
      for (int it = gw; it < 11776; it += NGW) { int r = it;
          if (tr_mat<0>(r, win, 2080, 0, 1024, 256, (bf16_t*)(ws + WS_W_AB1), 0, 0.125f, scr, lane)) continue;
          if (tr_mat<0>(r, win, 2080, 256, 1024, 1280, (bf16_t*)(ws + WS_W_AB1), 256, 1.f, scr, lane)) continue;
          if (tr_mat<0>(r, (const float*)(ws + WS_FOLDG), 512, 0, 1024, 512, (bf16_t*)(ws + WS_W_AB1), 1536, 1.f, scr, lane)) continue;
          if (tr_mat<0>(r, (const float*)(ws + WS_FOLDF), 1024, 0, 1024, 1024, (bf16_t*)(ws + WS_W_FT), 0, 1.f, scr, lane)) continue;
          if (tr_mat<0>(r, ap->in[9], 1024, 0, 1024, 1024, (bf16_t*)(ws + WS_W_ABO), 0, 1.f, scr, lane)) continue;
          if (tr_mat<1>(r, ap->in[16], FFH, 0, 1024, FFH, (bf16_t*)(ws + WS_W_GU0), 0, 1.f, scr, lane)) continue;
          if (tr_mat<2>(r, ap->in[17], FFH, 0, 1024, FFH, (bf16_t*)(ws + WS_W_GU0), 0, 1.f, scr, lane)) continue;
          if (tr_mat<0>(r, ap->in[18], 1024, 0, FFH, 1024, (bf16_t*)(ws + WS_W_D0), 0, 1.f, scr, lane)) continue;
          if (tr_mat<0>(r, ap->in[11], 1536, 0, 1024, 1536, (bf16_t*)(ws + WS_W_QKV), 0, 1.f, scr, lane)) continue;
          if (tr_mat<0>(r, ap->in[14], 1024, 0, 1024, 1024, (bf16_t*)(ws + WS_W_CO), 0, 1.f, scr, lane)) continue;
          if (tr_mat<1>(r, ap->in[16] + (size_t)1024 * FFH, FFH, 0, 1024, FFH, (bf16_t*)(ws + WS_W_GU1), 0, 1.f, scr, lane)) continue;
          if (tr_mat<2>(r, ap->in[17] + (size_t)1024 * FFH, FFH, 0, 1024, FFH, (bf16_t*)(ws + WS_W_GU1), 0, 1.f, scr, lane)) continue;
          if (tr_mat<0>(r, ap->in[18] + (size_t)1024 * FFH, 1024, 0, FFH, 1024, (bf16_t*)(ws + WS_W_D1), 0, 1.f, scr, lane)) continue;
      } } }
    GRID_SYNC();
    { PHASE_VARS
      if (PH(4)) { pg8::Gemm g{H, (const bf16_t*)(ws + WS_W_AB1), TT, 2048, 1024}; pg8::StaticOrder S; S.init(TT, 2048, G, bx);
        Epi<EM_AB1> E{(bf16_t*)(ws + WS_QKVR), nullptr, nullptr, (float*)(ws + WS_G), nullptr, nullptr, ap->in[5], ap->in[7]};
        pg8::gemm_phase<Epi<EM_AB1>, pg8::StaticOrder, true, true>(lds3, g, S, E); } }
    { PHASE_VARS
      if (PH(5)) { pg8::Gemm g{(const bf16_t*)(ws + WS_W_FT), H, 1024, TT, 1024}; pg8::StaticOrder S; S.init(1024, TT, G, bx);
        Epi<EM_AB1T> E{(bf16_t*)((unsigned char*)out + OUT_YTP), (bf16_t*)((unsigned char*)out + OUT_YTS), nullptr, nullptr, nullptr, nullptr, nullptr, nullptr};
        pg8::gemm_phase<Epi<EM_AB1T>, pg8::StaticOrder, true, true>(lds3, g, S, E); } }
    GRID_SYNC();
    { PHASE_VARS
      if (PH(6)) { pg8::Gemm g{(const bf16_t*)(ws + WS_DS4), (const bf16_t*)((unsigned char*)out + OUT_YTP), 4096, 4096, 8192}; pg8::StaticOrder S; S.init(4096, 4096, G, bx);
        Epi<EM_FNETP> E{H, nullptr, nullptr, nullptr, nullptr, nullptr, nullptr, nullptr};
        pg8::gemm_phase<Epi<EM_FNETP>, pg8::StaticOrder, true, true>(lds3, g, S, E); } }
    { PHASE_VARS
      if (PH(7)) { pg8::Gemm g{(const bf16_t*)(ws + WS_DS2), (const bf16_t*)((unsigned char*)out + OUT_YTS), 2048, 4096, 4096}; pg8::StaticOrder S; S.init(2048, 4096, G, (bx + G / 2) % G);
        Epi<EM_FNETS> E{H, nullptr, nullptr, nullptr, nullptr, nullptr, nullptr, nullptr};
        pg8::gemm_phase<Epi<EM_FNETS>, pg8::StaticOrder, true, true>(lds3, g, S, E); } }
    { PHASE_VARS
      if (PH(8)) if (bx < G / 2) for (int item = bx; item < 3072; item += G / 2)
          gla_a_item(item, (const bf16_t*)(ws + WS_QKVR), (const float*)(ws + WS_G), (bf16_t*)((unsigned char*)out + OUT_DST), (float*)(ws + WS_DEC), lds, tid, wave, lane); }
    GRID_SYNC();
    { PHASE_VARS
      if (PH(9)) for (int g2 = gt; g2 < 131072; g2 += NGT) p_scan((bf16_t*)((unsigned char*)out + OUT_DST), (const float*)(ws + WS_DEC), g2); }
    GRID_SYNC();
    { PHASE_VARS
      if (PH(10)) for (int item = bx; item < 3072; item += G)
          gla_c_item(item, (const bf16_t*)(ws + WS_QKVR), (const float*)(ws + WS_G), (const bf16_t*)((unsigned char*)out + OUT_DST), ap->in[8], H, lds, tid, wave, lane); }
    GRID_SYNC();
    { PHASE_VARS
      if (PH(11)) { pg8::Gemm g{H, (const bf16_t*)(ws + WS_W_ABO), TT, 1024, 1024}; pg8::StaticOrder S; S.init(TT, 1024, G, bx);
        Epi<EM_RESIN> E{nullptr, nullptr, nullptr, out, ap->in[0], ap->in[1], nullptr, nullptr};
        pg8::gemm_phase<Epi<EM_RESIN>, pg8::StaticOrder, true, true>(lds3, g, S, E); } }
    GRID_SYNC();
    ffn_block<0>(lds3);
    GRID_SYNC();
    { PHASE_VARS
      if (PH(12)) p_norm(out, out + (size_t)TP * DM, ap->in[10], H, gw, NGW, lane); }
    GRID_SYNC();
    { PHASE_VARS
      if (PH(13)) { pg8::Gemm g{H, (const bf16_t*)(ws + WS_W_QKV), TT, 1536, 1024}; pg8::StaticOrder S; S.init(TT, 1536, G, bx);
        Epi<EM_QKV> E{(bf16_t*)(ws + WS_Q), (bf16_t*)(ws + WS_K), (bf16_t*)(ws + WS_V), nullptr, nullptr, nullptr, nullptr, nullptr};
        pg8::gemm_phase<Epi<EM_QKV>, pg8::StaticOrder, true, true>(lds3, g, S, E); } }
    GRID_SYNC();
    { PHASE_VARS
      if (PH(14)) p_qkrope((bf16_t*)(ws + WS_Q), (bf16_t*)(ws + WS_K), ap->in[12], ap->in[13], (const float2*)(ws + WS_ROPE), gw, NGW, lane); }
    GRID_SYNC();
    { PHASE_VARS
      if (PH(15)) { const int vx = bx & 7, vi = bx >> 3;
        bf16_t* Qb = (bf16_t*)(ws + WS_Q); bf16_t* Kb = (bf16_t*)(ws + WS_K); bf16_t* Vb = (bf16_t*)(ws + WS_V); bf16_t* AO = (bf16_t*)(ws + WS_AO);
        for (int i6 = 0; i6 < (PROBE_ATTN ? 12 : 6); ++i6) { const int i = i6 % 6;
            int b, kvh, hq, qb, row0, seq;
            if (i < 4) { const int combo = vx * 2 + (i >> 1), u = (i & 1) * 32 + vi; b = combo >> 1; kvh = combo & 1; hq = kvh * 4 + (u >> 4); qb = u & 15; row0 = b * 4096; seq = 4096; }
            else { const int combo = vx * 2 + (i - 4), u = vi; b = combo >> 1; kvh = combo & 1; hq = kvh * 4 + (u >> 3); qb = u & 7; row0 = TP + b * 2048; seq = 2048; }
            attn::attn_dense_body<attn::bf16>(Qb + (size_t)(row0 + qb * 256) * 1024 + hq * 128, Kb + (size_t)row0 * 256 + kvh * 128, Vb + (size_t)row0 * 256 + kvh * 128,
                                              AO + (size_t)(row0 + qb * 256) * 1024 + hq * 128, seq, (char*)lds);
            __syncthreads();
        } } }
    GRID_SYNC();
    { PHASE_VARS
      if (PH(16)) { pg8::Gemm g{(const bf16_t*)(ws + WS_AO), (const bf16_t*)(ws + WS_W_CO), TT, 1024, 1024}; pg8::StaticOrder S; S.init(TT, 1024, G, bx);
        Epi<EM_RES> E{nullptr, nullptr, nullptr, out, nullptr, nullptr, nullptr, nullptr};
        pg8::gemm_phase<Epi<EM_RES>, pg8::StaticOrder, true, true>(lds3, g, S, E); } }
    GRID_SYNC();
    ffn_block<1>(lds3);
}

extern "C" void kernel_launch(void* const* d_in, const int* in_sizes, int n_in, void* d_out, int out_size, void* d_ws, size_t ws_size, hipStream_t stream) {
    static int grid = 0;
    if (grid == 0) {
        int dev = 0, cus = 0, per_cu = 0;
        if (n_in != 19 || out_size != TT * DM || ws_size < WS_END) { fprintf(stderr, "kernel_launch: unexpected shapes: n_in %d out %d ws %zu (need %zu)\n", n_in, out_size, ws_size, (size_t)WS_END); grid = -1; return; }
        if (hipGetDevice(&dev) != hipSuccess || hipDeviceGetAttribute(&cus, hipDeviceAttributeMultiprocessorCount, dev) != hipSuccess) { fprintf(stderr, "kernel_launch: device query failed\n"); grid = -1; return; }
        if (hipFuncSetAttribute((const void*)mega_fwd, hipFuncAttributeMaxDynamicSharedMemorySize, LDS_BYTES) != hipSuccess) { fprintf(stderr, "kernel_launch: hipFuncSetAttribute failed\n"); grid = -1; return; }
        if (hipOccupancyMaxActiveBlocksPerMultiprocessor(&per_cu, (const void*)mega_fwd, 512, LDS_BYTES) != hipSuccess || per_cu < 1) fprintf(stderr, "kernel_launch: occupancy query reports %d blocks per CU\n", per_cu);
        (void)hipGetLastError();
        if (cus != 256) { fprintf(stderr, "kernel_launch: built for a 256-CU device, found %d\n", cus); grid = -1; return; }
        grid = 256;
    }
    if (grid < 0) return;
    if (hipMemsetAsync((char*)d_ws + WS_CTL, 0, CTL_BYTES, stream) != hipSuccess) { fprintf(stderr, "kernel_launch: memset failed\n"); return; }
    Args a{};
    for (int i = 0; i < 19; ++i) a.in[i] = (const float*)d_in[i];
    a.out = (float*)d_out; a.ws = (unsigned char*)d_ws;
    void* args[] = {&a};
    const hipError_t e = hipLaunchCooperativeKernel((const void*)mega_fwd, dim3(grid), dim3(512), args, LDS_BYTES, stream);
    if (e != hipSuccess) fprintf(stderr, "kernel_launch: cooperative launch failed: %s\n", hipGetErrorString(e));
}
```

Measured before the change: 4.402 ms.

## Fuse RMSNorm into GEMM epilogues and halve FNet DFT using real symmetry

The standalone RMSNorm phases are removed. Residual-add epilogues now write the gain-scaled bf16 activations directly and accumulate per-row sum-of-squares with atomics, and the consuming GEMM epilogues apply the row rstd (and, for the transposed FNet projection, a per-column rstd). The FNet DFT GEMM is split into separate cosine and sine GEMMs over half the frequencies, and a combine pass exploits conjugate symmetry to rebuild the full output plus a Nyquist term. This cuts grid syncs, norm passes and DFT FLOPs, at the cost of float atomics and extra combine passes.

```diff
diff --git a/kernel.hip b/kernel.hip
--- a/kernel.hip
+++ b/kernel.hip
@@ -178,10 +178,15 @@
 constexpr size_t WS_W_GU1 = 32 * MiB;
 constexpr size_t WS_W_D1 = 43 * MiB;
 constexpr size_t WS_DEC = 49 * MiB;
-constexpr size_t WS_DS4 = 51 * MiB;
-constexpr size_t WS_DS2 = 115 * MiB;
-constexpr size_t WS_H = 131 * MiB;
-constexpr size_t WS_BIG = 227 * MiB;
+constexpr size_t WS_C4 = 51 * MiB, WS_S4 = 67 * MiB;
+constexpr size_t WS_C2 = 83 * MiB, WS_S2 = 87 * MiB;
+constexpr size_t WS_PCP = 91 * MiB, WS_PSP = 107 * MiB;
+constexpr size_t WS_PCS = 123 * MiB, WS_PSS = 131 * MiB;
+constexpr size_t WS_SSQ = 1 * MiB + 256 * 1024;
+constexpr size_t WS_XBA = 51 * MiB;
+constexpr size_t WS_XBB = 147 * MiB;
+constexpr size_t WS_H = WS_XBB;
+constexpr size_t WS_BIG = 243 * MiB;
 constexpr size_t WS_QKVR = WS_BIG;
 constexpr size_t WS_G = WS_BIG + 144 * MiB;
 constexpr size_t WS_FOLDF = WS_BIG;
@@ -189,7 +194,7 @@
 constexpr size_t WS_ACT = WS_BIG;
 constexpr size_t WS_Q = WS_BIG, WS_K = WS_BIG + 96 * MiB, WS_V = WS_BIG + 120 * MiB, WS_AO = WS_BIG + 144 * MiB;
 constexpr size_t WS_END = WS_BIG + 264 * MiB;
-constexpr size_t OUT_YTP = 0, OUT_YTS = 64 * MiB, OUT_DST = 96 * MiB;
+constexpr size_t OUT_YTPC = 0, OUT_YTPS = 32 * MiB, OUT_YTSC = 64 * MiB, OUT_YTSS = 80 * MiB, OUT_DST = 96 * MiB;
 
 DEVI float bf2f(bf16_t x) { return __uint_as_float(((unsigned)x) << 16); }
 DEVI unsigned pk2(float lo, float hi) { f32x2_t v = {lo, hi}; bf16x2_t b = __builtin_convertvector(v, bf16x2_t); return __builtin_bit_cast(unsigned, b); }
@@ -204,18 +209,42 @@
 DEVI float silu(float z) { return z / (1.f + __expf(-z)); }
 
 enum { EM_AB1, EM_AB1T, EM_FNETP, EM_FNETS, EM_RESIN, EM_RES, EM_GLU, EM_QKV };
-template <int MODE> struct Epi {
+template <int MODE, bool NEXT = false> struct Epi {
     static constexpr bool PERM = true, AFTER_DRAIN = false;
     bf16_t* O0; bf16_t* O1; bf16_t* O2; float* F0; const float* X0; const float* X1; const float* B0; const float* B1;
+    const float* SQI; float* SQO; bf16_t* XBN; const float* GN;
+    DEVI float rstd_of(int row) const { return rsqrtf(SQI[row] * (1.f / 1024.f) + EPS); }
     DEVI void operator()(const f32x4 (&acc)[2][2][4][2], const pg8::Unit& u, int wr, int wc, int fr, int fq) const {
         const int rbase = u.pm * 256 + wr * 64 + fr, cb = wc * 32 + 8 * fq;
+        f32x4 ga[2][2];
+        if constexpr (NEXT) {
+#pragma unroll
+            for (int bj = 0; bj < 2; ++bj) { ga[bj][0] = *(const f32x4*)(GN + u.pn * 256 + bj * 128 + cb); ga[bj][1] = *(const f32x4*)(GN + u.pn * 256 + bj * 128 + cb + 4); } }
+        if constexpr (MODE == EM_AB1T) {
+#pragma unroll
+            for (int bj = 0; bj < 2; ++bj) { const f32x4 s0 = *(const f32x4*)(SQI + u.pn * 256 + bj * 128 + cb), s1 = *(const f32x4*)(SQI + u.pn * 256 + bj * 128 + cb + 4);
+#pragma unroll
+                for (int j = 0; j < 4; ++j) { ga[bj][0][j] = rsqrtf(s0[j] * (1.f / 1024.f) + EPS); ga[bj][1][j] = rsqrtf(s1[j] * (1.f / 1024.f) + EPS); } } }
+        float rsv[2][4];
+        if constexpr (MODE == EM_AB1 || MODE == EM_GLU || MODE == EM_QKV) {
+#pragma unroll
+            for (int ai = 0; ai < 2; ++ai)
+#pragma unroll
+                for (int m = 0; m < 4; ++m) rsv[ai][m] = SQI[rbase + ai * 128 + m * 16];
+#pragma unroll
+            for (int ai = 0; ai < 2; ++ai)
+#pragma unroll
+                for (int m = 0; m < 4; ++m) rsv[ai][m] = rsqrtf(rsv[ai][m] * (1.f / 1024.f) + EPS);
+        }
 #pragma unroll
         for (int ai = 0; ai < 2; ++ai)
 #pragma unroll
             for (int m = 0; m < 4; ++m) {
                 const int row = rbase + ai * 128 + m * 16;
+                float rs = 1.f, ssq = 0.f;
+                if constexpr (MODE == EM_AB1 || MODE == EM_GLU || MODE == EM_QKV) rs = rsv[ai][m];
                 if constexpr (MODE == EM_GLU) {
-                    const f32x4 g0 = acc[ai][0][m][0], g1 = acc[ai][0][m][1], u0 = acc[ai][1][m][0], u1 = acc[ai][1][m][1];
+                    const f32x4 g0 = acc[ai][0][m][0] * rs, g1 = acc[ai][0][m][1] * rs, u0 = acc[ai][1][m][0] * rs, u1 = acc[ai][1][m][1] * rs;
                     f32x4 a, b;
 #pragma unroll
                     for (int j = 0; j < 4; ++j) { a[j] = silu(g0[j]) * u0[j]; b[j] = silu(g1[j]) * u1[j]; }
@@ -223,8 +252,9 @@
                 } else {
 #pragma unroll
                     for (int bj = 0; bj < 2; ++bj) {
-                        const f32x4 v0 = acc[ai][bj][m][0], v1 = acc[ai][bj][m][1];
+                        f32x4 v0 = acc[ai][bj][m][0] * rs, v1 = acc[ai][bj][m][1] * rs;
                         const int c = bj * 128 + cb;
+                        if constexpr (MODE == EM_AB1T) { v0 = v0 * ga[bj][0]; v1 = v1 * ga[bj][1]; }
                         if constexpr (MODE == EM_AB1) {
                             if (u.pn < 6) { *(u32x4*)(O0 + (size_t)row * 1536 + u.pn * 256 + c) = pk8(v0, v1); }
                             else { const int dir = u.pn - 6; const float* bias = dir ? B1 : B0;
@@ -236,24 +266,26 @@
                         } else if constexpr (MODE == EM_AB1T) {
                             const int cc = row, t0 = u.pn * 256;
                             bf16_t* dst;
-                            if (t0 < TP) { const int b = t0 >> 12, s = (t0 & 4095) + c; dst = O0 + ((size_t)(b * 512 + (cc & 511)) * 8192 + (cc >> 9) * 4096 + s); }
-                            else { const int tt = t0 - TP, b = tt >> 11, s = (tt & 2047) + c; dst = O1 + ((size_t)(b * 512 + (cc & 511)) * 4096 + (cc >> 9) * 2048 + s); }
+                            if (t0 < TP) { const int b = t0 >> 12, s = (t0 & 4095) + c; dst = O0 + (size_t)(cc >> 9) * (4096 * 4096) + (size_t)(b * 512 + (cc & 511)) * 4096 + s; }
+                            else { const int tt = t0 - TP, b = tt >> 11, s = (tt & 2047) + c; dst = O1 + (size_t)(cc >> 9) * (4096 * 2048) + (size_t)(b * 512 + (cc & 511)) * 2048 + s; }
                             *(u32x4*)dst = pk8(v0, v1);
                         } else if constexpr (MODE == EM_FNETP) {
-                            const int tok = (u.pn >> 1) * 4096 + row;
-                            *(u32x4*)(O0 + (size_t)tok * 1024 + 512 + (u.pn & 1) * 256 + c) = pk8(v0, v1);
+                            *(u32x4*)(O0 + ((size_t)(u.pn >> 1) * 2048 + row) * 512 + (u.pn & 1) * 256 + c) = pk8(v0, v1);
                         } else if constexpr (MODE == EM_FNETS) {
-                            const int tok = TP + (u.pn >> 1) * 2048 + row;
-                            *(u32x4*)(O0 + (size_t)tok * 1024 + 512 + (u.pn & 1) * 256 + c) = pk8(v0, v1);
+                            *(u32x4*)(O0 + ((size_t)(u.pn >> 1) * 1024 + row) * 512 + (u.pn & 1) * 256 + c) = pk8(v0, v1);
                         } else if constexpr (MODE == EM_RESIN) {
                             const float* xp = (row < TP ? X0 + (size_t)row * 1024 : X1 + (size_t)(row - TP) * 1024) + u.pn * 256 + c;
                             float* op = F0 + (size_t)row * 1024 + u.pn * 256 + c;
-                            const f32x4 x0 = *(const f32x4*)xp, x1 = *(const f32x4*)(xp + 4);
-                            *(f32x4*)op = x0 + v0; *(f32x4*)(op + 4) = x1 + v1;
+                            const f32x4 x0 = *(const f32x4*)xp + v0, x1 = *(const f32x4*)(xp + 4) + v1;
+                            *(f32x4*)op = x0; *(f32x4*)(op + 4) = x1;
+                            if constexpr (NEXT) { ssq += (x0[0] * x0[0] + x0[1] * x0[1]) + (x0[2] * x0[2] + x0[3] * x0[3]) + (x1[0] * x1[0] + x1[1] * x1[1]) + (x1[2] * x1[2] + x1[3] * x1[3]);
+                                *(u32x4*)(XBN + (size_t)row * 1024 + u.pn * 256 + c) = pk8(x0 * ga[bj][0], x1 * ga[bj][1]); }
                         } else if constexpr (MODE == EM_RES) {
                             float* op = F0 + (size_t)row * 1024 + u.pn * 256 + c;
-                            const f32x4 x0 = *(const f32x4*)op, x1 = *(const f32x4*)(op + 4);
-                            *(f32x4*)op = x0 + v0; *(f32x4*)(op + 4) = x1 + v1;
+                            const f32x4 x0 = *(const f32x4*)op + v0, x1 = *(const f32x4*)(op + 4) + v1;
+                            *(f32x4*)op = x0; *(f32x4*)(op + 4) = x1;
+                            if constexpr (NEXT) { ssq += (x0[0] * x0[0] + x0[1] * x0[1]) + (x0[2] * x0[2] + x0[3] * x0[3]) + (x1[0] * x1[0] + x1[1] * x1[1]) + (x1[2] * x1[2] + x1[3] * x1[3]);
+                                *(u32x4*)(XBN + (size_t)row * 1024 + u.pn * 256 + c) = pk8(x0 * ga[bj][0], x1 * ga[bj][1]); }
                         } else if constexpr (MODE == EM_QKV) {
                             bf16_t* dst;
                             if (u.pn < 4) dst = O0 + (size_t)row * 1024 + u.pn * 256 + c;
@@ -262,6 +294,7 @@
                             *(u32x4*)dst = pk8(v0, v1);
                         }
                     }
+                    if constexpr (NEXT) { ssq += __shfl_xor(ssq, 16); ssq += __shfl_xor(ssq, 32); if (fq == 0) atomicAdd(SQO + row, ssq); }
                 }
             }
     }
@@ -290,20 +323,45 @@
     }
     __syncthreads();
 }
-DEVI void p_dft(bf16_t* DS, int S, int logS, int gt, int NGT) {
-    const int lri = logS - 2;
-    const long total = (long)S << lri;
+DEVI void p_dft(bf16_t* C, bf16_t* Sn, int S, int logS, int gt, int NGT) {
+    const int lri = logS - 3;
+    const long total = (long)(S / 2) << lri;
     const float nrm = rsqrtf((float)S * 128.f), xs = 2.f / (float)S;
-    for (long it = gt; it < total; it += NGT) {
-        const int k = (int)(it >> lri), c8 = (int)(it & ((1 << lri) - 1)), col0 = c8 * 8, part = col0 >= S, s0 = col0 - part * S;
+    for (long it = gt; it < 2 * total; it += NGT) {
+        const int part = it >= total; const long i2 = part ? it - total : it;
+        const int k = (int)(i2 >> lri), s0 = (int)(i2 & ((1 << lri) - 1)) * 8;
         float v[8];
 #pragma unroll
-        for (int j = 0; j < 8; ++j) { const int idx = (k * (s0 + j)) & (S - 1); const float x = (float)idx * xs; v[j] = (part ? -sinpif(x) : cospif(x)) * nrm; }
+        for (int j = 0; j < 8; ++j) { const int idx = (k * (s0 + j)) & (S - 1); const float x = (float)idx * xs; v[j] = (part ? sinpif(x) : cospif(x)) * nrm; }
         u32x4 w; w.x = pk2(v[0], v[1]); w.y = pk2(v[2], v[3]); w.z = pk2(v[4], v[5]); w.w = pk2(v[6], v[7]);
-        *(u32x4*)(DS + (size_t)k * (2 * S) + col0) = w;
-    }
-}
-DEVI void p_norm(const float* src0, const float* src1, const float* gain, bf16_t* H, int gw, int NGW, int lane) {
+        *(u32x4*)((part ? Sn : C) + (size_t)k * S + s0) = w;
+    }
+}
+DEVI void p_fcombine(const bf16_t* PC, const bf16_t* PS, bf16_t* MIX, int tokbase, int S, int logSH, int gt, int NGT) {
+    const int total = 8 << (logSH + 6);
+    for (int it = gt; it < total; it += NGT) {
+        const int ch = it & 63, k = (it >> 6) & ((1 << logSH) - 1), b = it >> (6 + logSH);
+        const u32x4 pc = *(const u32x4*)(PC + ((size_t)(b << logSH) + k) * 512 + ch * 8), ps = *(const u32x4*)(PS + ((size_t)(b << logSH) + k) * 512 + ch * 8);
+        u32x4 lo, hi;
+#pragma unroll
+        for (int j = 0; j < 4; ++j) { const float c0 = __uint_as_float(pc[j] << 16), c1 = __uint_as_float(pc[j] & 0xffff0000u), s0 = __uint_as_float(ps[j] << 16), s1 = __uint_as_float(ps[j] & 0xffff0000u);
+            lo[j] = pk2(c0 - s0, c1 - s1); hi[j] = pk2(c0 + s0, c1 + s1); }
+        *(u32x4*)(MIX + (size_t)(tokbase + b * S + k) * 1024 + 512 + ch * 8) = lo;
+        if (k) *(u32x4*)(MIX + (size_t)(tokbase + b * S + S - k) * 1024 + 512 + ch * 8) = hi;
+    }
+}
+DEVI void p_fmid(const bf16_t* YC, bf16_t* MIX, int tokbase, int S, int gw, int NGW, int lane) {
+    const float nrm = rsqrtf((float)S * 128.f);
+    for (int r = gw; r < 4096; r += NGW) {
+        const bf16_t* row = YC + (size_t)r * S; float acc = 0.f;
+        for (int s0 = lane * 8; s0 < S; s0 += 512) { const u32x4 w = *(const u32x4*)(row + s0);
+#pragma unroll
+            for (int j = 0; j < 4; ++j) acc += __uint_as_float(w[j] << 16) - __uint_as_float(w[j] & 0xffff0000u); }
+        acc = wave_sum(acc);
+        if (lane == 0) MIX[(size_t)(tokbase + (r >> 9) * S + S / 2) * 1024 + 512 + (r & 511)] = f2bf(acc * nrm);
+    }
+}
+DEVI void p_norm(const float* src0, const float* src1, const float* gain, bf16_t* H, float* SQ, int gw, int NGW, int lane) {
     f32x4 gv[4];
 #pragma unroll
     for (int j = 0; j < 4; ++j) gv[j] = *((const f32x4*)gain + lane + 64 * j);
@@ -312,7 +370,7 @@
         f32x4 v[4]; float s = 0.f;
 #pragma unroll
         for (int j = 0; j < 4; ++j) { v[j] = xr[64 * j]; s += (v[j].x * v[j].x + v[j].y * v[j].y) + (v[j].z * v[j].z + v[j].w * v[j].w); }
-        const float rstd = rsqrtf(wave_sum(s) * (1.f / DM) + EPS);
+        const float rstd = 1.f; { const float tot = wave_sum(s); if (lane == 0) SQ[m] = tot; }
         u32x2* o8 = (u32x2*)(H + (size_t)m * DM) + lane;
 #pragma unroll
         for (int j = 0; j < 4; ++j) { u32x2 w; w.x = pk2(v[j].x * rstd * gv[j].x, v[j].y * rstd * gv[j].y); w.y = pk2(v[j].z * rstd * gv[j].z, v[j].w * rstd * gv[j].w); o8[64 * j] = w; }
@@ -749,19 +807,21 @@
 #define GRID_SYNC() do { CArgsP ap_ = (CArgsP)__builtin_amdgcn_kernarg_segment_ptr(); asm volatile("" : "+s"(ap_)); \
     XcdBarrier b_; b_.bar = (unsigned*)(ap_->ws + WS_CTL) + CW_BAR; b_.x = xb_xcc_id(); b_.st = (volatile LAS3 unsigned*)(lds3 + MISC_OFF); xcd_barrier(b_); } while (0)
 
+#define SSQP(k) ((float*)(ws + WS_SSQ) + (size_t)(k) * TT)
 template <int LAYER> DEVI void ffn_block(LAS3 unsigned char* lds3) {
     { PHASE_VARS
-      if (PH(17)) p_norm(out, out + (size_t)TP * DM, ap->in[15] + LAYER * 1024, H, gw, NGW, lane); }
-    GRID_SYNC();
-    { PHASE_VARS
-      for (int rep_ = 0; rep_ < (PROBE_GLU ? 2 : 1); ++rep_) if (PH(18)) { pg8::Gemm g{H, (const bf16_t*)(ws + (LAYER ? WS_W_GU1 : WS_W_GU0)), TT, 2 * FFH, 1024}; pg8::StaticOrder S; S.init(TT, 2 * FFH, G, bx);
-        Epi<EM_GLU> E{(bf16_t*)(ws + WS_ACT), nullptr, nullptr, nullptr, nullptr, nullptr, nullptr, nullptr};
+      for (int rep_ = 0; rep_ < (PROBE_GLU ? 2 : 1); ++rep_) if (PH(18)) { pg8::Gemm g{(const bf16_t*)(ws + WS_XBA), (const bf16_t*)(ws + (LAYER ? WS_W_GU1 : WS_W_GU0)), TT, 2 * FFH, 1024}; pg8::StaticOrder S; S.init(TT, 2 * FFH, G, bx);
+        Epi<EM_GLU> E{(bf16_t*)(ws + WS_ACT), nullptr, nullptr, nullptr, nullptr, nullptr, nullptr, nullptr, SSQP(LAYER ? 3 : 1), nullptr, nullptr, nullptr};
         pg8::gemm_phase<Epi<EM_GLU>, pg8::StaticOrder, true, true>(lds3, g, S, E); } }
     GRID_SYNC();
     { PHASE_VARS
       if (PH(19)) { pg8::Gemm g{(const bf16_t*)(ws + WS_ACT), (const bf16_t*)(ws + (LAYER ? WS_W_D1 : WS_W_D0)), TT, 1024, FFH}; pg8::StaticOrder S; S.init(TT, 1024, G, bx);
-        Epi<EM_RES> E{nullptr, nullptr, nullptr, out, nullptr, nullptr, nullptr, nullptr};
-        pg8::gemm_phase<Epi<EM_RES>, pg8::StaticOrder, true, true>(lds3, g, S, E); } }
+        if constexpr (LAYER == 0) {
+            Epi<EM_RES, true> E{nullptr, nullptr, nullptr, out, nullptr, nullptr, nullptr, nullptr, nullptr, SSQP(2), (bf16_t*)(ws + WS_XBB), ap->in[10]};
+            pg8::gemm_phase<Epi<EM_RES, true>, pg8::StaticOrder, true, true>(lds3, g, S, E);
+        } else {
+            Epi<EM_RES> E{nullptr, nullptr, nullptr, out, nullptr, nullptr, nullptr, nullptr, nullptr, nullptr, nullptr, nullptr};
+            pg8::gemm_phase<Epi<EM_RES>, pg8::StaticOrder, true, true>(lds3, g, S, E); } } }
 }
 
 __global__ void __launch_bounds__(512, 2) mega_fwd(Args a_unused) {
@@ -773,10 +833,11 @@
       (void)xcd_barrier_post((unsigned*)(ap0->ws + WS_CTL) + CW_BAR, (volatile LAS3 unsigned*)(lds3 + MISC_OFF)); }
     { PHASE_VARS
       if (PH(0)) p_fold(ap->in[3], ap->in[4], ap->in[6], (float*)(ws + WS_FOLDF), (float*)(ws + WS_FOLDG), (float*)lds, gw, NGW, lane);
-      if (PH(1)) { p_dft((bf16_t*)(ws + WS_DS4), 4096, 12, gt, NGT); p_dft((bf16_t*)(ws + WS_DS2), 2048, 11, gt, NGT); }
+      if (PH(1)) { p_dft((bf16_t*)(ws + WS_C4), (bf16_t*)(ws + WS_S4), 4096, 12, gt, NGT); p_dft((bf16_t*)(ws + WS_C2), (bf16_t*)(ws + WS_S2), 2048, 11, gt, NGT); }
       if (gt < 2048) { const int idx = gt >> 5, i = gt & 31; const float inv = powf(10000.f, -(float)(2 * i) * (1.f / 64.f)); const float ang = (float)idx * inv;
           ((float2*)(ws + WS_ROPE))[gt] = make_float2((float)cos((double)ang), (float)sin((double)ang)); }
-      if (PH(2)) p_norm(ap->in[0], ap->in[1], ap->in[2], H, gw, NGW, lane); }
+      for (int i = gt; i < 3 * TT; i += NGT) SSQP(1)[i] = 0.f;
+      if (PH(2)) p_norm(ap->in[0], ap->in[1], ap->in[2], (bf16_t*)(ws + WS_XBB), SSQP(0), gw, NGW, lane); }
     GRID_SYNC_CG();
     { PHASE_VARS
       if (PH(3)) { float* scr = (float*)(lds + wave * 16384);
@@ -798,28 +859,41 @@
       } } }
     GRID_SYNC();
     { PHASE_VARS
-      if (PH(4)) { pg8::Gemm g{H, (const bf16_t*)(ws + WS_W_AB1), TT, 2048, 1024}; pg8::StaticOrder S; S.init(TT, 2048, G, bx);
-        Epi<EM_AB1> E{(bf16_t*)(ws + WS_QKVR), nullptr, nullptr, (float*)(ws + WS_G), nullptr, nullptr, ap->in[5], ap->in[7]};
+      if (PH(4)) { pg8::Gemm g{(const bf16_t*)(ws + WS_XBB), (const bf16_t*)(ws + WS_W_AB1), TT, 2048, 1024}; pg8::StaticOrder S; S.init(TT, 2048, G, bx);
+        Epi<EM_AB1> E{(bf16_t*)(ws + WS_QKVR), nullptr, nullptr, (float*)(ws + WS_G), nullptr, nullptr, ap->in[5], ap->in[7], SSQP(0), nullptr, nullptr, nullptr};
         pg8::gemm_phase<Epi<EM_AB1>, pg8::StaticOrder, true, true>(lds3, g, S, E); } }
     { PHASE_VARS
-      if (PH(5)) { pg8::Gemm g{(const bf16_t*)(ws + WS_W_FT), H, 1024, TT, 1024}; pg8::StaticOrder S; S.init(1024, TT, G, bx);
-        Epi<EM_AB1T> E{(bf16_t*)((unsigned char*)out + OUT_YTP), (bf16_t*)((unsigned char*)out + OUT_YTS), nullptr, nullptr, nullptr, nullptr, nullptr, nullptr};
+      if (PH(5)) { pg8::Gemm g{(const bf16_t*)(ws + WS_W_FT), (const bf16_t*)(ws + WS_XBB), 1024, TT, 1024}; pg8::StaticOrder S; S.init(1024, TT, G, bx);
+        Epi<EM_AB1T> E{(bf16_t*)((unsigned char*)out + OUT_YTPC), (bf16_t*)((unsigned char*)out + OUT_YTSC), nullptr, nullptr, nullptr, nullptr, nullptr, nullptr, SSQP(0), nullptr, nullptr, nullptr};
         pg8::gemm_phase<Epi<EM_AB1T>, pg8::StaticOrder, true, true>(lds3, g, S, E); } }
     GRID_SYNC();
     { PHASE_VARS
-      if (PH(6)) { pg8::Gemm g{(const bf16_t*)(ws + WS_DS4), (const bf16_t*)((unsigned char*)out + OUT_YTP), 4096, 4096, 8192}; pg8::StaticOrder S; S.init(4096, 4096, G, bx);
-        Epi<EM_FNETP> E{H, nullptr, nullptr, nullptr, nullptr, nullptr, nullptr, nullptr};
+      if (PH(6)) { pg8::Gemm g{(const bf16_t*)(ws + WS_C4), (const bf16_t*)((unsigned char*)out + OUT_YTPC), 2048, 4096, 4096}; pg8::StaticOrder S; S.init(2048, 4096, G, bx);
+        Epi<EM_FNETP> E{(bf16_t*)(ws + WS_PCP), nullptr, nullptr, nullptr, nullptr, nullptr, nullptr, nullptr, nullptr, nullptr, nullptr, nullptr};
         pg8::gemm_phase<Epi<EM_FNETP>, pg8::StaticOrder, true, true>(lds3, g, S, E); } }
     { PHASE_VARS
-      if (PH(7)) { pg8::Gemm g{(const bf16_t*)(ws + WS_DS2), (const bf16_t*)((unsigned char*)out + OUT_YTS), 2048, 4096, 4096}; pg8::StaticOrder S; S.init(2048, 4096, G, (bx + G / 2) % G);
-        Epi<EM_FNETS> E{H, nullptr, nullptr, nullptr, nullptr, nullptr, nullptr, nullptr};
+      if (PH(6)) { pg8::Gemm g{(const bf16_t*)(ws + WS_S4), (const bf16_t*)((unsigned char*)out + OUT_YTPS), 2048, 4096, 4096}; pg8::StaticOrder S; S.init(2048, 4096, G, (bx + G / 2) % G);
+        Epi<EM_FNETP> E{(bf16_t*)(ws + WS_PSP), nullptr, nullptr, nullptr, nullptr, nullptr, nullptr, nullptr, nullptr, nullptr, nullptr, nullptr};
+        pg8::gemm_phase<Epi<EM_FNETP>, pg8::StaticOrder, true, true>(lds3, g, S, E); } }
+    { PHASE_VARS
+      if (PH(7)) { pg8::Gemm g{(const bf16_t*)(ws + WS_C2), (const bf16_t*)((unsigned char*)out + OUT_YTSC), 1024, 4096, 2048}; pg8::StaticOrder S; S.init(1024, 4096, G, (bx + G / 2) % G);
+        Epi<EM_FNETS> E{(bf16_t*)(ws + WS_PCS), nullptr, nullptr, nullptr, nullptr, nullptr, nullptr, nullptr, nullptr, nullptr, nullptr, nullptr};
         pg8::gemm_phase<Epi<EM_FNETS>, pg8::StaticOrder, true, true>(lds3, g, S, E); } }
     { PHASE_VARS
-      if (PH(8)) if (bx < G / 2) for (int item = bx; item < 3072; item += G / 2)
-          gla_a_item(item, (const bf16_t*)(ws + WS_QKVR), (const float*)(ws + WS_G), (bf16_t*)((unsigned char*)out + OUT_DST), (float*)(ws + WS_DEC), lds, tid, wave, lane); }
-    GRID_SYNC();
-    { PHASE_VARS
-      if (PH(9)) for (int g2 = gt; g2 < 131072; g2 += NGT) p_scan((bf16_t*)((unsigned char*)out + OUT_DST), (const float*)(ws + WS_DEC), g2); }
+      if (PH(7)) { pg8::Gemm g{(const bf16_t*)(ws + WS_S2), (const bf16_t*)((unsigned char*)out + OUT_YTSS), 1024, 4096, 2048}; pg8::StaticOrder S; S.init(1024, 4096, G, (bx + G / 4) % G);
+        Epi<EM_FNETS> E{(bf16_t*)(ws + WS_PSS), nullptr, nullptr, nullptr, nullptr, nullptr, nullptr, nullptr, nullptr, nullptr, nullptr, nullptr};
+        pg8::gemm_phase<Epi<EM_FNETS>, pg8::StaticOrder, true, true>(lds3, g, S, E); } }
+    { PHASE_VARS
+      if (PH(8)) { const int half = G / 2;
+        if (bx < half) { for (int item = bx; item < 2048; item += half) gla_a_item(item, (const bf16_t*)(ws + WS_QKVR), (const float*)(ws + WS_G), (bf16_t*)((unsigned char*)out + OUT_DST), (float*)(ws + WS_DEC), lds, tid, wave, lane); }
+        else { for (int item = 2048 + bx - half; item < 3072; item += half) gla_a_item(item, (const bf16_t*)(ws + WS_QKVR), (const float*)(ws + WS_G), (bf16_t*)((unsigned char*)out + OUT_DST), (float*)(ws + WS_DEC), lds, tid, wave, lane); } } }
+    GRID_SYNC();
+    { PHASE_VARS
+      if (PH(9)) for (int g2 = gt; g2 < 131072; g2 += NGT) p_scan((bf16_t*)((unsigned char*)out + OUT_DST), (const float*)(ws + WS_DEC), g2);
+      p_fcombine((const bf16_t*)(ws + WS_PCP), (const bf16_t*)(ws + WS_PSP), H, 0, 4096, 11, gt, NGT);
+      p_fcombine((const bf16_t*)(ws + WS_PCS), (const bf16_t*)(ws + WS_PSS), H, TP, 2048, 10, gt, NGT);
+      p_fmid((const bf16_t*)((unsigned char*)out + OUT_YTPC), H, 0, 4096, gw, NGW, lane);
+      p_fmid((const bf16_t*)((unsigned char*)out + OUT_YTSC), H, TP, 2048, gw, NGW, lane); }
     GRID_SYNC();
     { PHASE_VARS
       if (PH(10)) for (int item = bx; item < 3072; item += G)
@@ -827,17 +901,14 @@
     GRID_SYNC();
     { PHASE_VARS
       if (PH(11)) { pg8::Gemm g{H, (const bf16_t*)(ws + WS_W_ABO), TT, 1024, 1024}; pg8::StaticOrder S; S.init(TT, 1024, G, bx);
-        Epi<EM_RESIN> E{nullptr, nullptr, nullptr, out, ap->in[0], ap->in[1], nullptr, nullptr};
-        pg8::gemm_phase<Epi<EM_RESIN>, pg8::StaticOrder, true, true>(lds3, g, S, E); } }
+        Epi<EM_RESIN, true> E{nullptr, nullptr, nullptr, out, ap->in[0], ap->in[1], nullptr, nullptr, nullptr, SSQP(1), (bf16_t*)(ws + WS_XBA), ap->in[15]};
+        pg8::gemm_phase<Epi<EM_RESIN, true>, pg8::StaticOrder, true, true>(lds3, g, S, E); } }
     GRID_SYNC();
     ffn_block<0>(lds3);
     GRID_SYNC();
     { PHASE_VARS
-      if (PH(12)) p_norm(out, out + (size_t)TP * DM, ap->in[10], H, gw, NGW, lane); }
-    GRID_SYNC();
-    { PHASE_VARS
-      if (PH(13)) { pg8::Gemm g{H, (const bf16_t*)(ws + WS_W_QKV), TT, 1536, 1024}; pg8::StaticOrder S; S.init(TT, 1536, G, bx);
-        Epi<EM_QKV> E{(bf16_t*)(ws + WS_Q), (bf16_t*)(ws + WS_K), (bf16_t*)(ws + WS_V), nullptr, nullptr, nullptr, nullptr, nullptr};
+      if (PH(13)) { pg8::Gemm g{(const bf16_t*)(ws + WS_XBB), (const bf16_t*)(ws + WS_W_QKV), TT, 1536, 1024}; pg8::StaticOrder S; S.init(TT, 1536, G, bx);
+        Epi<EM_QKV> E{(bf16_t*)(ws + WS_Q), (bf16_t*)(ws + WS_K), (bf16_t*)(ws + WS_V), nullptr, nullptr, nullptr, nullptr, nullptr, SSQP(2), nullptr, nullptr, nullptr};
         pg8::gemm_phase<Epi<EM_QKV>, pg8::StaticOrder, true, true>(lds3, g, S, E); } }
     GRID_SYNC();
     { PHASE_VARS
@@ -857,8 +928,8 @@
     GRID_SYNC();
     { PHASE_VARS
       if (PH(16)) { pg8::Gemm g{(const bf16_t*)(ws + WS_AO), (const bf16_t*)(ws + WS_W_CO), TT, 1024, 1024}; pg8::StaticOrder S; S.init(TT, 1024, G, bx);
-        Epi<EM_RES> E{nullptr, nullptr, nullptr, out, nullptr, nullptr, nullptr, nullptr};
-        pg8::gemm_phase<Epi<EM_RES>, pg8::StaticOrder, true, true>(lds3, g, S, E); } }
+        Epi<EM_RES, true> E{nullptr, nullptr, nullptr, out, nullptr, nullptr, nullptr, nullptr, nullptr, SSQP(3), (bf16_t*)(ws + WS_XBA), ap->in[15] + 1024};
+        pg8::gemm_phase<Epi<EM_RES, true>, pg8::StaticOrder, true, true>(lds3, g, S, E); } }
     GRID_SYNC();
     ffn_block<1>(lds3);
 }
```

After: 4.211 ms. 1.05x faster.
